# Optimization experiments

Hardware: AMD Instinct MI355X
Metric: run time of the kernel (lower is better)

## Reference

```python
"""One inference step of a hybrid chunk-causal streaming encoder (1 layer).

Layer (pre-norm, adaLN-conditioned, single mixer sub-layer):
  shift, scale, gate = silu(c) @ w_ada + b_ada
  h = RMSNorm(x) * (1 + scale) + shift
  z = h @ w_in   (one combined projection, columns partitioned into
                  q | k | v | attn SiLU gate | conv GLU input | conv SiLU gate | merge gates)
  branch A: sliding-window GQA (16 q heads, 4 kv heads, head_dim 64, rotary) with
            learned per-head sinks; frame in chunk j reads all frames of chunks j-2..j
  branch B: Conformer conv module: GLU -> causal depthwise conv (width 31) ->
            LayerNorm over channels -> swish -> pointwise projection
  each branch output * silu(own gate path) -> own projection to D_MODEL
  merged = sigmoid(gA) * pA + sigmoid(gB) * pB ; x = x + gate * (merged @ w_out)
Final RMSNorm.

Inputs:
  x_prompt (BATCH, SEQ, D_MODEL), x_sample (DEC_BATCH, DEC_SEQ, D_MODEL)
  c_prompt (BATCH, D_MODEL), c_sample (DEC_BATCH, D_MODEL)
  cache_k, cache_v (DEPTH, DEC_BATCH, WIN_CACHE, N_KV_HEADS, HEAD_DIM)  rotary-applied keys / values
     of the newest WIN_CACHE = min(WINDOW, PAST_LEN) cached frames
  state_conv (DEPTH, DEC_BATCH, CONV_WIDTH-1, CONV_DIM)  last GLU outputs (depthwise conv input)
Returns the tuple
  (y_prompt (BATCH, SEQ, D_MODEL),
   y_sample (DEC_BATCH, DEC_SEQ, D_MODEL),
   new_k_prompt (DEPTH, BATCH, WIN_CACHE, N_KV_HEADS, HEAD_DIM),
   new_v_prompt (DEPTH, BATCH, WIN_CACHE, N_KV_HEADS, HEAD_DIM),
   new_conv_prompt (DEPTH, BATCH, CONV_WIDTH-1, CONV_DIM),
   new_k_sample (DEPTH, DEC_BATCH, WIN_CACHE, N_KV_HEADS, HEAD_DIM),
   new_v_sample (DEPTH, DEC_BATCH, WIN_CACHE, N_KV_HEADS, HEAD_DIM),
   new_conv_sample (DEPTH, DEC_BATCH, CONV_WIDTH-1, CONV_DIM))
"""
import jax, jax.numpy as jnp
from jax import lax

D_MODEL = 2048
BATCH = 8
SEQ = 4096
DEPTH = 1
DEC_BATCH = 32
DEC_SEQ = 32
PAST_LEN = 1024

CHUNK = 64
N_HEADS = 16
N_KV_HEADS = 4
HEAD_DIM = 64
GROUP = N_HEADS // N_KV_HEADS
ATTN_DIM = N_HEADS * HEAD_DIM
KV_DIM = N_KV_HEADS * HEAD_DIM
WINDOW = 128
WIN_CHUNKS = WINDOW // CHUNK
CONV_DIM = 1024
CONV_WIDTH = 31
ROPE_THETA = 10000.0
RMS_EPS = 1e-6
LN_EPS = 1e-5
NEG_INF = -1e30

Q_END = ATTN_DIM
K_END = Q_END + KV_DIM
V_END = K_END + KV_DIM
GA_END = V_END + ATTN_DIM
CU_END = GA_END + 2 * CONV_DIM
GB_END = CU_END + CONV_DIM
IN_DIM = GB_END + 2 * D_MODEL
IN_SPLITS = (Q_END, K_END, V_END, GA_END, CU_END, GB_END)


def _rmsnorm(x, g):
    x32 = x.astype(jnp.float32)
    y = x32 * lax.rsqrt(jnp.mean(x32 * x32, axis=-1, keepdims=True) + RMS_EPS)
    return (y * g.astype(jnp.float32)).astype(x.dtype)


def _rope(x, pos):
    half = HEAD_DIM // 2
    inv = ROPE_THETA ** (-2.0 * jnp.arange(half, dtype=jnp.float32) / HEAD_DIM)
    ang = pos.astype(jnp.float32)[:, None] * inv[None, :]
    cos = jnp.cos(ang)[None, :, None, :]
    sin = jnp.sin(ang)[None, :, None, :]
    x1 = x[..., :half].astype(jnp.float32)
    x2 = x[..., half:].astype(jnp.float32)
    out = jnp.concatenate([x1 * cos - x2 * sin, x2 * cos + x1 * sin], axis=-1)
    return out.astype(x.dtype)


def _in_proj(x, c, norm_g, w_ada, b_ada, w_in, pos):
    mod = jax.nn.silu(c) @ w_ada + b_ada
    shift, scale, gate = jnp.split(mod[:, None, :], 3, axis=-1)
    h = _rmsnorm(x, norm_g) * (1 + scale) + shift
    z = h @ w_in
    q, k, v, ga, cu, gb, mg = jnp.split(z, IN_SPLITS, axis=-1)
    b, t, _ = x.shape
    q = _rope(q.reshape(b, t, N_HEADS, HEAD_DIM), pos)
    k = _rope(k.reshape(b, t, N_KV_HEADS, HEAD_DIM), pos)
    v = v.reshape(b, t, N_KV_HEADS, HEAD_DIM)
    u = cu[..., :CONV_DIM] * jax.nn.sigmoid(cu[..., CONV_DIM:])
    return q, k, v, ga, u, gb, mg, gate


def _attend(q, k, v, mask, sinks):
    s = jnp.einsum('...qkgd,...skd->...kgqs', q, k,
                   preferred_element_type=jnp.float32) * (HEAD_DIM ** -0.5)
    if mask is not None:
        s = jnp.where(mask, s, NEG_INF)
    sink = sinks.astype(jnp.float32).reshape(N_KV_HEADS, GROUP)[:, :, None, None]
    m = jnp.maximum(jnp.max(s, axis=-1, keepdims=True), sink)
    e = jnp.exp(s - m)
    p = e / (jnp.sum(e, axis=-1, keepdims=True) + jnp.exp(sink - m))
    return jnp.einsum('...kgqs,...skd->...qkgd', p.astype(v.dtype), v)


def _band_attention(q, k, v, sinks):
    b, s = q.shape[0], q.shape[1]
    nc = s // CHUNK
    qc = q.reshape(b, nc, CHUNK, N_KV_HEADS, GROUP, HEAD_DIM)
    kc = k.reshape(b, nc, CHUNK, N_KV_HEADS, HEAD_DIM)
    vc = v.reshape(b, nc, CHUNK, N_KV_HEADS, HEAD_DIM)
    padw = ((0, 0), (WIN_CHUNKS, 0), (0, 0), (0, 0), (0, 0))
    kp = jnp.pad(kc, padw)
    vp = jnp.pad(vc, padw)
    kb = jnp.concatenate([kp[:, i:i + nc] for i in range(WIN_CHUNKS + 1)], axis=2)
    vb = jnp.concatenate([vp[:, i:i + nc] for i in range(WIN_CHUNKS + 1)], axis=2)
    src = jnp.arange(nc)[:, None] - WIN_CHUNKS + jnp.arange(WIN_CHUNKS + 1)[None, :]
    valid = jnp.repeat(src >= 0, CHUNK, axis=1)
    mask = valid[:, None, None, None, :]
    o = _attend(qc, kb, vb, mask, sinks)
    return o.reshape(b, s, ATTN_DIM)


def _conv_branch(u_ctx, w_dw, b_dw, ln_g, ln_b):
    y = lax.conv_general_dilated(u_ctx, w_dw[:, None, :], window_strides=(1,),
                                 padding='VALID',
                                 dimension_numbers=('NWC', 'WIO', 'NWC'),
                                 feature_group_count=CONV_DIM) + b_dw
    y32 = y.astype(jnp.float32)
    mu = jnp.mean(y32, axis=-1, keepdims=True)
    var = jnp.mean(jnp.square(y32 - mu), axis=-1, keepdims=True)
    yn = (y32 - mu) * lax.rsqrt(var + LN_EPS) * ln_g.astype(jnp.float32) + ln_b.astype(jnp.float32)
    return jax.nn.silu(yn).astype(u_ctx.dtype)


def _out_proj(x, attn_o, conv_o, ga, gb, mg, gate, w_proj_a, w_proj_b, w_out):
    pa = (attn_o * jax.nn.silu(ga)) @ w_proj_a
    pb = (conv_o * jax.nn.silu(gb)) @ w_proj_b
    merged = jax.nn.sigmoid(mg[..., :D_MODEL]) * pa + jax.nn.sigmoid(mg[..., D_MODEL:]) * pb
    return x + gate * (merged @ w_out)


def setup_inputs(seed: int = 0) -> dict:
    key = jax.random.key(seed)
    ks = jax.random.split(key, 20)
    f32 = jnp.float32
    win_cache = min(WINDOW, PAST_LEN)
    nrm = lambda k, shp, s: jax.random.normal(k, shp, f32) * s
    return {
        "x_prompt": nrm(ks[0], (BATCH, SEQ, D_MODEL), 1.0),
        "x_sample": nrm(ks[1], (DEC_BATCH, DEC_SEQ, D_MODEL), 1.0),
        "c_prompt": nrm(ks[2], (BATCH, D_MODEL), 1.0),
        "c_sample": nrm(ks[3], (DEC_BATCH, D_MODEL), 1.0),
        "cache_k": nrm(ks[4], (DEPTH, DEC_BATCH, win_cache, N_KV_HEADS, HEAD_DIM), 1.0),
        "cache_v": nrm(ks[5], (DEPTH, DEC_BATCH, win_cache, N_KV_HEADS, HEAD_DIM), 1.0),
        "state_conv": nrm(ks[6], (DEPTH, DEC_BATCH, CONV_WIDTH - 1, CONV_DIM), 0.5),
        "norm_g": 1.0 + nrm(ks[7], (DEPTH, D_MODEL), 0.02),
        "w_ada": nrm(ks[8], (DEPTH, D_MODEL, 3 * D_MODEL), 0.5 * D_MODEL ** -0.5),
        "b_ada": nrm(ks[9], (DEPTH, 3 * D_MODEL), 0.02),
        "w_in": nrm(ks[10], (DEPTH, D_MODEL, IN_DIM), D_MODEL ** -0.5),
        "sinks": nrm(ks[11], (DEPTH, N_HEADS), 1.0),
        "w_dw": nrm(ks[12], (DEPTH, CONV_WIDTH, CONV_DIM), CONV_WIDTH ** -0.5),
        "b_dw": nrm(ks[13], (DEPTH, CONV_DIM), 0.02),
        "ln_g": 1.0 + nrm(ks[14], (DEPTH, CONV_DIM), 0.02),
        "ln_b": nrm(ks[15], (DEPTH, CONV_DIM), 0.02),
        "w_proj_a": nrm(ks[16], (DEPTH, ATTN_DIM, D_MODEL), ATTN_DIM ** -0.5),
        "w_proj_b": nrm(ks[17], (DEPTH, CONV_DIM, D_MODEL), CONV_DIM ** -0.5),
        "w_out": nrm(ks[18], (DEPTH, D_MODEL, D_MODEL), D_MODEL ** -0.5),
        "final_g": 1.0 + nrm(ks[19], (D_MODEL,), 0.02),
    }


def reference(x_prompt, x_sample, c_prompt, c_sample, cache_k, cache_v, state_conv,
              norm_g, w_ada, b_ada, w_in, sinks, w_dw, b_dw, ln_g, ln_b,
              w_proj_a, w_proj_b, w_out, final_g):
    seq = x_prompt.shape[1]
    dec_seq = x_sample.shape[1]
    n_win = cache_k.shape[2]
    pos_p = jnp.arange(seq)
    pos_s = PAST_LEN + jnp.arange(dec_seq)
    xp, xs = x_prompt, x_sample
    kp_l, vp_l, cp_l, ks_l, vs_l, cs_l = [], [], [], [], [], []
    for l in range(DEPTH):
        q, k, v, ga, u, gb, mg, gate = _in_proj(xp, c_prompt, norm_g[l], w_ada[l], b_ada[l], w_in[l], pos_p)
        attn_o = _band_attention(q, k, v, sinks[l])
        u_ctx = jnp.pad(u, ((0, 0), (CONV_WIDTH - 1, 0), (0, 0)))
        conv_o = _conv_branch(u_ctx, w_dw[l], b_dw[l], ln_g[l], ln_b[l])
        xp = _out_proj(xp, attn_o, conv_o, ga, gb, mg, gate, w_proj_a[l], w_proj_b[l], w_out[l])
        kp_l.append(k[:, -n_win:])
        vp_l.append(v[:, -n_win:])
        cp_l.append(u[:, -(CONV_WIDTH - 1):])
        q, k, v, ga, u, gb, mg, gate = _in_proj(xs, c_sample, norm_g[l], w_ada[l], b_ada[l], w_in[l], pos_s)
        k_all = jnp.concatenate([cache_k[l], k], axis=1)
        v_all = jnp.concatenate([cache_v[l], v], axis=1)
        qs = q.reshape(q.shape[0], dec_seq, N_KV_HEADS, GROUP, HEAD_DIM)
        attn_o = _attend(qs, k_all, v_all, None, sinks[l]).reshape(q.shape[0], dec_seq, ATTN_DIM)
        u_ctx = jnp.concatenate([state_conv[l], u], axis=1)
        conv_o = _conv_branch(u_ctx, w_dw[l], b_dw[l], ln_g[l], ln_b[l])
        xs = _out_proj(xs, attn_o, conv_o, ga, gb, mg, gate, w_proj_a[l], w_proj_b[l], w_out[l])
        ks_l.append(k_all[:, -n_win:])
        vs_l.append(v_all[:, -n_win:])
        cs_l.append(u_ctx[:, -(CONV_WIDTH - 1):])
    y_prompt = _rmsnorm(xp, final_g)
    y_sample = _rmsnorm(xs, final_g)
    new_k_prompt = jnp.stack(kp_l)
    new_v_prompt = jnp.stack(vp_l)
    new_conv_prompt = jnp.stack(cp_l)
    new_k_sample = jnp.stack(ks_l)
    new_v_sample = jnp.stack(vs_l)
    new_conv_sample = jnp.stack(cs_l)
    return (y_prompt, y_sample, new_k_prompt, new_v_prompt, new_conv_prompt, new_k_sample, new_v_sample, new_conv_sample)
```

## Files before the change

### kernel.hip

```cpp
#include <hip/hip_runtime.h>
#include <cstdio>
#include <cstdint>

#define GAS __attribute__((address_space(1)))
#define LAS __attribute__((address_space(3)))
typedef unsigned short bf16_t;
typedef short bf16x8 __attribute__((ext_vector_type(8)));
typedef short s16x4 __attribute__((ext_vector_type(4)));
typedef float f32x2 __attribute__((ext_vector_type(2)));
typedef float f32x4 __attribute__((ext_vector_type(4)));
typedef float f32x16 __attribute__((ext_vector_type(16)));
typedef unsigned u32x2 __attribute__((ext_vector_type(2)));
typedef unsigned u32x4 __attribute__((ext_vector_type(4)));
typedef int i32x4 __attribute__((ext_vector_type(4)));
typedef int i32x8 __attribute__((ext_vector_type(8)));

constexpr int DM = 2048, NB_P = 8, SEQ = 4096, NB_S = 32, SEQ_S = 32, PAST = 1024;
constexpr int MP = NB_P * SEQ, MS = NB_S * SEQ_S, M = MP + MS;
constexpr int NQ = 1024, NKV = 256, CD = 1024, IN_DIM = 9728, NMG = 4096;
constexpr int NMOD = 40, MOD_N = 3 * DM, KS_ADA = 8;
constexpr int CW = 31, HIST = 30, WIN = 128;
constexpr float RMS_EPS = 1e-6f, LN_EPS = 1e-5f;
constexpr float LOG2E = 1.4426950408889634f;
constexpr float W8_SCALE = 32.0f, MG8_SCALE = 8.0f, A8_SCALE = 16.0f;
constexpr int PK_H8 = 2048, PK_W8 = 2048, PK_A12 = 1024, PK_WAB = 1024, PK_WO = 2048, PK_MG = 2048 + 128;
constexpr float QSCALE = 0.125f * LOG2E;

constexpr size_t OY = 0;
constexpr size_t OK_P = (size_t)M * DM;
constexpr size_t OV_P = OK_P + (size_t)NB_P * WIN * NKV;
constexpr size_t OC_P = OV_P + (size_t)NB_P * WIN * NKV;
constexpr size_t OK_S = OC_P + (size_t)NB_P * HIST * CD;
constexpr size_t OV_S = OK_S + (size_t)NB_S * WIN * NKV;
constexpr size_t OC_S = OV_S + (size_t)NB_S * WIN * NKV;
constexpr size_t OUT_TOTAL = OC_S + (size_t)NB_S * HIST * CD;

constexpr size_t MiB = 1u << 20;
constexpr size_t WS_CTL = 0, CTL_ZERO_BYTES = 1 * MiB;
constexpr size_t WS_GATE = 1 * MiB;
constexpr size_t WS_ROPE_C = 1 * MiB + 512 * 1024, WS_ROPE_S = 2 * MiB;
constexpr size_t WS_RSS = 8 * MiB;
constexpr size_t WS_PART = 8 * MiB;
constexpr size_t WS_WIN = 24 * MiB;
constexpr size_t WS_WA = 62 * MiB, WS_WB = 66 * MiB, WS_WO = 70 * MiB;
constexpr size_t WS_H = 80 * MiB;
constexpr size_t WS_Q = 212 * MiB;
constexpr size_t WS_K = 278 * MiB, WS_V = 295 * MiB;
constexpr size_t WS_SGA = 312 * MiB, WS_U = 378 * MiB, WS_SGB = 444 * MiB;
constexpr size_t WS_YPRE = WS_SGA;
static_assert(WS_U == WS_SGA + (size_t)66 * MiB && WS_SGB == WS_U + (size_t)66 * MiB, "YPRE overlay");
constexpr size_t WS_SMG = 510 * MiB;
constexpr size_t WS_A2 = 774 * MiB;
constexpr size_t WS_UH = 840 * MiB;
constexpr size_t WS_ZROW = 842 * MiB;
constexpr size_t WS_UX = 842 * MiB + 65536;
constexpr size_t WS_HG = 4 * MiB;
constexpr size_t WS_A1 = 843 * MiB;
constexpr size_t WS_W8 = 881 * MiB;
constexpr size_t WS_H8 = 902 * MiB;
constexpr size_t WS_END = 973 * MiB;
static_assert(WS_A1 + (size_t)M * PK_A12 <= WS_W8 && WS_W8 + (size_t)IN_DIM * PK_W8 <= WS_H8 && WS_H8 + (size_t)M * PK_H8 <= WS_END && WS_A2 + (size_t)M * PK_A12 <= WS_UH, "ws map 4");
static_assert(WS_WA + (size_t)DM * PK_WAB <= WS_WB && WS_WB + (size_t)DM * PK_WAB <= WS_WO && WS_WO + (size_t)DM * PK_WO <= WS_H, "ws map 5");
static_assert(WS_RSS + (size_t)M * 64 * 4 <= WS_WIN && WS_PART + (size_t)KS_ADA * NMOD * MOD_N * 4 <= WS_WIN && WS_WIN + (size_t)IN_DIM * DM * 2 <= WS_WA, "ws map 1");
static_assert(WS_H + (size_t)M * DM * 2 <= WS_Q && WS_Q + (size_t)M * NQ * 2 <= WS_K && WS_K + (size_t)M * NKV * 2 <= WS_V && WS_V + (size_t)M * NKV * 2 <= WS_SGA, "ws map 2");
static_assert(WS_SMG + (size_t)M * NMG * 2 <= WS_A2 && WS_A2 + (size_t)M * CD * 2 <= WS_UH, "ws map 3");
constexpr int CW_TMO = 0, CW_CODE = 1, CW_BAR = 4096;

constexpr int RING_OFF = 0, RING_BYTES = 131072;
constexpr int LDSCTL_OFF = 144384, MISC_OFF = LDSCTL_OFF + 320;
constexpr int LDS_BYTES = 147456;
constexpr int NWAVES = 8;

#define LDS_WAIT() asm volatile("s_waitcnt lgkmcnt(0)" ::: "memory")
#define VM_WAIT() asm volatile("s_waitcnt vmcnt(0)" ::: "memory")
__device__ __forceinline__ unsigned cvt_pk_bf16(float lo, float hi) { unsigned r; asm volatile("v_cvt_pk_bf16_f32 %0, %1, %2" : "=v"(r) : "v"(lo), "v"(hi)); return r; }
__device__ __forceinline__ float bf_lo(unsigned u) { return __uint_as_float(u << 16); }
__device__ __forceinline__ float bf_hi(unsigned u) { return __uint_as_float(u & 0xffff0000u); }
__device__ __forceinline__ float fast_sigmoid(float x) { return __builtin_amdgcn_rcpf(1.0f + __builtin_amdgcn_exp2f(-LOG2E * x)); }
__device__ __forceinline__ u32x4 pack8(f32x4 a, f32x4 b) { u32x4 w; w.x = cvt_pk_bf16(a[0], a[1]); w.y = cvt_pk_bf16(a[2], a[3]); w.z = cvt_pk_bf16(b[0], b[1]); w.w = cvt_pk_bf16(b[2], b[3]); return w; }
__device__ __forceinline__ float sat8(float x) { return __builtin_amdgcn_fmed3f(x, -448.0f, 448.0f); }
__device__ __forceinline__ int cvt2_fp8(float a, float b, int old, bool hi) { return hi ? __builtin_amdgcn_cvt_pk_fp8_f32(sat8(a), sat8(b), old, true) : __builtin_amdgcn_cvt_pk_fp8_f32(sat8(a), sat8(b), old, false); }
__device__ __forceinline__ u32x2 pack8_fp8(f32x4 a, f32x4 b) { int w0 = cvt2_fp8(a[0], a[1], 0, false); w0 = cvt2_fp8(a[2], a[3], w0, true);
    int w1 = cvt2_fp8(b[0], b[1], 0, false); w1 = cvt2_fp8(b[2], b[3], w1, true); u32x2 r; r.x = (unsigned)w0; r.y = (unsigned)w1; return r; }
__device__ __forceinline__ float wave_sum(float v) {
#pragma unroll
    for (int o = 1; o < 64; o <<= 1) v += __shfl_xor(v, o);
    return v;
}

namespace pg8 {
constexpr int BM = 256, BK = 64, HALF = 128, HTB = HALF * BK * 2, STAGE_BYTES = 8 * HTB, NXCD = 8, WGM = 8;
__host__ __device__ __forceinline__ int lds_byte(int r, int c) { const int st = (r >> 4) * 2 + (c >> 5), rr = r & 15, cc = c & 31, ob = rr * 64 + cc * 2; return st * 1024 + (ob ^ (((ob >> 9) & 1) << 5)); }
__host__ __device__ __forceinline__ void stage_rc(int b, int& R, int& C) { const int st = b / 1024, sb = b % 1024, swz = sb ^ (((sb >> 9) & 1) << 5); R = (st >> 1) * 16 + swz / 64; C = (st & 1) * 32 + (swz % 64) / 2; }
__host__ __device__ __forceinline__ int perm32(int rho) { const int n = rho >> 4, i = rho & 15; return 8 * (i >> 2) + 4 * n + (i & 3); }

__host__ __device__ __forceinline__ int lds_byte8(int r, int cb) { const int st = (r >> 4) * 2 + (cb >> 6), ob = (r & 15) * 64 + (cb & 63); return st * 1024 + (ob ^ (((ob >> 9) & 1) << 4)); }
__host__ __device__ __forceinline__ void stage_rc8(int b, int& R, int& CB) { const int st = b / 1024, sb = b % 1024, swz = sb ^ (((sb >> 9) & 1) << 4); R = (st >> 1) * 16 + swz / 64; CB = (st & 1) * 64 + swz % 64; }
struct Unit { int pm, pn, sel, qm; };
struct Gemm { const void* A0; const void* A1; const void* B0; const void* B1; int K; int pitchA = 0, pitchB = 0; };

struct Order {
    int nM, nN, nwg, G, c, pair, vcu, qtail, wgm, pmode = 0, nM2 = 0, nN2 = 0, nM3 = 0, nN3 = 0, cut = 0, nb = 0;
    __device__ __forceinline__ void init(int M_, int N_, int G_, int c_, int pair_, int vcu_, int qtail_, int wgm_) { wgm = wgm_; nM = M_ / BM; nN = N_ / BM; nwg = nM * nN; G = G_; c = c_; pair = pair_; vcu = vcu_;
        qtail = (qtail_ && (nwg % G_) != 0 && (nwg % G_) * 4 <= G_) ? 1 : 0; }
    __device__ __forceinline__ void init_inproj(int mode, int G_, int c_, int vcu_, int wgm_, int nb_) { wgm = wgm_; G = G_; c = c_; pair = 0; vcu = vcu_; qtail = 0; pmode = mode;
        nM = 8; nN = mode == 3 ? 2 : 36; nM2 = 4; nN2 = mode == 3 ? 10 : 28; nM3 = mode == 3 ? 1 : 120; nN3 = mode == 3 ? 8 : 38; nwg = nM * nN + nM2 * nN2 + nM3 * nN3;
        nb = nb_; cut = 0; if (nb_ > 0) { const int rest = nwg - 2 * (G_ - nb_); cut = rest > 0 ? (rest + G_ - 1) / G_ : 0; } }
    __device__ __forceinline__ bool next(int i, Unit& u) const {
        const int ii = pair ? (i >> 1) : i;
        long L = (long)ii * G + c; u.qm = 15;
        if (nb > 0 && ii >= cut) { if (c < nb) return false; L = (long)cut * G + (long)(ii - cut) * (G - nb) + (c - nb); }
        if (qtail && ii == nwg / G) { L = (long)ii * G + (vcu >> 2); u.qm = 1 << (vcu & 3); if ((vcu >> 2) >= nwg % G) return false; }
        if (L >= nwg) return false;
        asm volatile("" : "+s"(u.qm));
        int wgid = (int)L; { const int q = nwg / NXCD, r = nwg % NXCD, xcd = wgid % NXCD, off = wgid / NXCD; wgid = (xcd < r ? xcd * (q + 1) : r * (q + 1) + (xcd - r) * q) + off; }
        int rM = nM, rN = nN, rect = 0;
        if (pmode >= 3 && wgid >= nM * nN) { wgid -= nM * nN; rM = nM2; rN = nN2; rect = 1; if (wgid >= nM2 * nN2) { wgid -= nM2 * nN2; rM = nM3; rN = nN3; rect = 2; } }
        const int nig = wgm * rN, gid = wgid / nig, fm = gid * wgm, gsz = (rM - fm) < wgm ? (rM - fm) : wgm;
        int pm = fm + ((wgid % nig) % gsz), pn = (wgid % nig) / gsz;
        u.sel = pair ? (i & 1) : 0;
        if (pmode == 3) {
            if (rect == 0) { pm = 16 * pm + 15; pn += 4; } else if (rect == 1) { pm += 128; pn = pn < 2 ? 4 + pn : 8 + pn; } else { pn += 10; u.sel = 1; }
        } else if (pmode == 4) {
            if (rect == 0) { pm = 16 * pm + 15; pn = pn < 4 ? pn : 2 + pn; } else if (rect == 1) { pm += 128; pn = pn < 4 ? pn : (pn < 8 ? 2 + pn : 10 + pn); } else pm += pm / 15;
        }
        u.pm = pm; u.pn = pn;
        return true;
    }
};

template <class Epi, bool ALIGN_EPI, bool SP2, bool FP8 = false>
__device__ __forceinline__ void gemm_phase(LAS unsigned char* lds, const Gemm g, const Order& S, const Epi& E) {
    const int tid = threadIdx.x, wid = __builtin_amdgcn_readfirstlane(tid >> 6), lane = tid & 63, wr = wid >> 2, wc = wid & 3, fr = lane & 15, fq = lane >> 4;
    const int K = g.K, PB = FP8 ? K : 2 * K, nt = PB / 128; const int KPA = (FP8 && g.pitchA) ? g.pitchA : K, KPB = (FP8 && g.pitchB) ? g.pitchB : K;
    unsigned voffA[2], voffB[2];
#pragma unroll
    for (int i = 0; i < 2; ++i) { int R, C; if constexpr (FP8) { stage_rc8(tid * 16 + i * 8192, R, C); } else { stage_rc(tid * 16 + i * 8192, R, C); }
        const int Rb = Epi::PERM ? ((R & ~31) + perm32(R & 31)) : R;
        if constexpr (FP8) { voffA[i] = (unsigned)(R * KPA + C); voffB[i] = (unsigned)(Rb * KPB + C); } else { voffA[i] = (unsigned)(R * K + C) * 2u; voffB[i] = (unsigned)(Rb * K + C) * 2u; } }
    const size_t kstep = (size_t)128;
    const size_t hstepA = (size_t)HALF * (FP8 ? KPA : PB), hstepB = (size_t)HALF * (FP8 ? KPB : PB);
    const size_t tstepA = 2 * hstepA, tstepB = 2 * hstepB;
    const unsigned ldsw = (unsigned)wid * 1024u;
    const int aoff = FP8 ? lds_byte8(wr * 64 + fr, fq * 32) : lds_byte(wr * 64 + fr, fq * 8), boff = FP8 ? lds_byte8(wc * 32 + fr, fq * 32) : lds_byte(wc * 32 + fr, fq * 8);
    const int aoff1 = FP8 ? lds_byte8(wr * 64 + fr, fq * 32 + 16) : 0, boff1 = FP8 ? lds_byte8(wc * 32 + fr, fq * 32 + 16) : 0;
#define PG8_SA(b, h) (((b) * 2 + (h)) * HTB)
#define PG8_SB(b, h) ((4 + (b) * 2 + (h)) * HTB)
#define PG8_STAGE(bufoff, gbase, voff) do { _Pragma("unroll") for (int _i = 0; _i < 2; ++_i) \
        __builtin_amdgcn_global_load_lds((const unsigned*)((const char*)(gbase) + (voff)[_i]), (LAS unsigned*)(lds + (bufoff) + ldsw + _i * 8192), 16, 0, 0); } while (0)
#define PG8_LDA(dst, b, h) do { _Pragma("unroll") for (int m = 0; m < 4; ++m) _Pragma("unroll") for (int k = 0; k < 2; ++k) dst[m][k] = *(const LAS bf16x8*)(lds + PG8_SA(b, h) + (FP8 ? (k ? aoff1 : aoff) : aoff + k * 1024) + m * 2048); } while (0)
#define PG8_LDB(dst, b, h) do { _Pragma("unroll") for (int n = 0; n < 2; ++n) _Pragma("unroll") for (int k = 0; k < 2; ++k) dst[n][k] = *(const LAS bf16x8*)(lds + PG8_SB(b, h) + (FP8 ? (k ? boff1 : boff) : boff + k * 1024) + n * 2048); } while (0)
#define PG8_CAT8(x) __builtin_shufflevector(__builtin_bit_cast(i32x4, (x)[0]), __builtin_bit_cast(i32x4, (x)[1]), 0, 1, 2, 3, 4, 5, 6, 7)
#define PG8_MMA(ai, bj, At, Bt) do { if (!(cur.qm & (1 << (2 * (ai) + (bj))))) break; __builtin_amdgcn_s_setprio(1); _Pragma("unroll") for (int m = 0; m < 4; ++m) _Pragma("unroll") for (int n = 0; n < 2; ++n) { \
        if constexpr (FP8) acc[ai][bj][m][n] = __builtin_amdgcn_mfma_scale_f32_16x16x128_f8f6f4(PG8_CAT8(Bt[n]), PG8_CAT8(At[m]), acc[ai][bj][m][n], 0, 0, 0, 0x7F7F7F7F, 0, 0x7F7F7F7F); \
        else { _Pragma("unroll") for (int k = 0; k < 2; ++k) acc[ai][bj][m][n] = __builtin_amdgcn_mfma_f32_16x16x32_bf16(Bt[n][k], At[m][k], acc[ai][bj][m][n], 0, 0, 0); } } __builtin_amdgcn_s_setprio(0); } while (0)
#define PG8_WAIT_V(n) asm volatile("s_waitcnt vmcnt(" #n ")" ::: "memory")
#define PG8_WAIT_L(n) asm volatile("s_waitcnt lgkmcnt(" #n ")" ::: "memory")
#define PG8_WAIT_V8X(first) do { if ((first) && nepi >= 46) PG8_WAIT_V(54); else if ((first) && nepi >= 30) PG8_WAIT_V(38); else if ((first) && nepi >= 14) PG8_WAIT_V(22); else if ((first) && nepi >= 6) PG8_WAIT_V(14); else PG8_WAIT_V(8); } while (0)
#define PG8_BAR __builtin_amdgcn_s_barrier()
#define PG8_SCHED __builtin_amdgcn_sched_barrier(0)
    Unit cur, nxt; int ui = 0, nepi = 0;
    if (!S.next(0, cur)) return;
    f32x4 acc[2][2][4][2];
#pragma unroll
    for (int a = 0; a < 2; ++a)
#pragma unroll
        for (int b = 0; b < 2; ++b)
#pragma unroll
            for (int m = 0; m < 4; ++m)
#pragma unroll
                for (int n = 0; n < 2; ++n) acc[a][b][m][n] = (f32x4){0.f, 0.f, 0.f, 0.f};
    bf16x8 At[4][2], B0[2][2], B1[2][2];
    const char* cA = (const char*)(cur.sel ? g.A1 : g.A0) + (size_t)cur.pm * tstepA; const char* cB = (const char*)(cur.sel ? g.B1 : g.B0) + (size_t)cur.pn * tstepB;
    if constexpr (SP2) {
        PG8_STAGE(PG8_SB(0, 0), cB, voffB); PG8_STAGE(PG8_SB(0, 1), cB + hstepB, voffB); PG8_STAGE(PG8_SA(0, 0), cA, voffA); PG8_STAGE(PG8_SA(0, 1), cA + hstepA, voffA);
        if (wr == 1) PG8_BAR;
        PG8_WAIT_V(2); PG8_BAR;
        PG8_STAGE(PG8_SB(1, 0), cB + kstep, voffB); PG8_STAGE(PG8_SA(1, 0), cA + kstep, voffA); PG8_STAGE(PG8_SB(1, 1), cB + hstepB + kstep, voffB);
        PG8_WAIT_V(6); PG8_BAR;
    } else {
        PG8_STAGE(PG8_SB(0, 0), cB, voffB); PG8_STAGE(PG8_SA(0, 0), cA, voffA); PG8_STAGE(PG8_SB(0, 1), cB + hstepB, voffB); PG8_STAGE(PG8_SA(0, 1), cA + hstepA, voffA);
        if (wr == 1) PG8_BAR;
        PG8_WAIT_V(4); PG8_BAR;
        PG8_STAGE(PG8_SB(1, 0), cB + kstep, voffB); PG8_STAGE(PG8_SA(1, 0), cA + kstep, voffA); PG8_STAGE(PG8_SB(1, 1), cB + hstepB + kstep, voffB);
        PG8_WAIT_V(6); PG8_BAR;
    }
    for (;;) {
        const bool has_next = S.next(ui + 1, nxt);
        const char* nA = has_next ? (const char*)(nxt.sel ? g.A1 : g.A0) + (size_t)nxt.pm * tstepA : cA; const char* nB = has_next ? (const char*)(nxt.sel ? g.B1 : g.B0) + (size_t)nxt.pn * tstepB : cB;
        for (int t = 0; t < nt; t += 2) {
            const bool last = (t == nt - 2);
            const char* a1 = cA + (size_t)(t + 1) * kstep;
            const char* a2 = last ? nA : cA + (size_t)(t + 2) * kstep; const char* b2 = last ? nB : cB + (size_t)(t + 2) * kstep;
            const char* a3 = a2 + kstep; const char* b3 = b2 + kstep;
            if constexpr (SP2) {
            PG8_LDB(B0, 0, 0); PG8_LDB(B1, 0, 1); PG8_SCHED; PG8_LDA(At, 0, 0); PG8_STAGE(PG8_SA(1, 1), a1 + hstepA, voffA);
            PG8_WAIT_V8X(t == 0); PG8_WAIT_L(0); PG8_BAR; PG8_MMA(0, 0, At, B0); PG8_MMA(0, 1, At, B1); PG8_BAR; PG8_SCHED;
            PG8_LDA(At, 0, 1); PG8_STAGE(PG8_SB(0, 0), b2, voffB); PG8_STAGE(PG8_SB(0, 1), b2 + hstepB, voffB); PG8_STAGE(PG8_SA(0, 0), a2, voffA);
            PG8_WAIT_V8X(t == 0); PG8_WAIT_L(0); PG8_BAR; PG8_MMA(1, 0, At, B0); PG8_MMA(1, 1, At, B1); PG8_BAR; PG8_SCHED;
            PG8_LDB(B0, 1, 0); PG8_LDB(B1, 1, 1); PG8_SCHED; PG8_LDA(At, 1, 0); PG8_STAGE(PG8_SA(0, 1), a2 + hstepA, voffA);
            PG8_WAIT_V(8); PG8_WAIT_L(0); PG8_BAR; PG8_MMA(0, 0, At, B0); PG8_MMA(0, 1, At, B1); PG8_BAR; PG8_SCHED;
            PG8_LDA(At, 1, 1); PG8_STAGE(PG8_SB(1, 0), b3, voffB); PG8_STAGE(PG8_SB(1, 1), b3 + hstepB, voffB); PG8_STAGE(PG8_SA(1, 0), a3, voffA);
            PG8_WAIT_V(8); PG8_WAIT_L(0); PG8_BAR; PG8_MMA(1, 0, At, B0); PG8_MMA(1, 1, At, B1); PG8_BAR; PG8_SCHED;
            } else {
            PG8_LDB(B0, 0, 0); PG8_SCHED; PG8_LDA(At, 0, 0); PG8_STAGE(PG8_SA(1, 1), a1 + hstepA, voffA);
            PG8_WAIT_L(8); PG8_BAR; PG8_WAIT_L(0); PG8_MMA(0, 0, At, B0); PG8_BAR; PG8_SCHED;
            PG8_LDB(B1, 0, 1); PG8_STAGE(PG8_SB(0, 0), b2, voffB);
            PG8_BAR; PG8_WAIT_L(0); PG8_MMA(0, 1, At, B1); PG8_BAR;
            PG8_LDA(At, 0, 1); PG8_STAGE(PG8_SA(0, 0), a2, voffA);
            PG8_BAR; PG8_WAIT_L(0); PG8_MMA(1, 0, At, B0); PG8_BAR; PG8_SCHED;
            PG8_STAGE(PG8_SB(0, 1), b2 + hstepB, voffB);
            PG8_WAIT_V(6); PG8_BAR; PG8_MMA(1, 1, At, B1); PG8_BAR;
            PG8_LDB(B0, 1, 0); PG8_SCHED; PG8_LDA(At, 1, 0); PG8_STAGE(PG8_SA(0, 1), a2 + hstepA, voffA);
            PG8_WAIT_L(8); PG8_BAR; PG8_WAIT_L(0); PG8_MMA(0, 0, At, B0); PG8_BAR; PG8_SCHED;
            PG8_LDB(B1, 1, 1); PG8_STAGE(PG8_SB(1, 0), b3, voffB);
            PG8_BAR; PG8_WAIT_L(0); PG8_MMA(0, 1, At, B1); PG8_BAR;
            PG8_LDA(At, 1, 1); PG8_STAGE(PG8_SA(1, 0), a3, voffA);
            PG8_BAR; PG8_WAIT_L(0); PG8_MMA(1, 0, At, B0); PG8_BAR; PG8_SCHED;
            PG8_STAGE(PG8_SB(1, 1), b3 + hstepB, voffB);
            PG8_WAIT_V(6); PG8_BAR; PG8_MMA(1, 1, At, B1); PG8_BAR;
            }
        }
        if constexpr (ALIGN_EPI) { if (wr == 0) PG8_BAR; }
        const bool keep = E(acc, cur, wr, wc, fr, fq); nepi = Epi::nvm(cur);
        if (!has_next) break;
        if (!keep) {
#pragma unroll
        for (int a = 0; a < 2; ++a)
#pragma unroll
            for (int b = 0; b < 2; ++b)
#pragma unroll
                for (int m = 0; m < 4; ++m)
#pragma unroll
                    for (int n = 0; n < 2; ++n) acc[a][b][m][n] = (f32x4){0.f, 0.f, 0.f, 0.f};
        }
        cur = nxt; cA = nA; cB = nB; ++ui;
        if constexpr (ALIGN_EPI) { if (wr == 1) PG8_BAR; }
    }
    PG8_WAIT_V(0);
    if constexpr (!ALIGN_EPI) { if (wr == 0) PG8_BAR; }
    PG8_BAR;
#undef PG8_SA
#undef PG8_SB
#undef PG8_STAGE
#undef PG8_LDA
#undef PG8_LDB
#undef PG8_MMA
#undef PG8_CAT8
#undef PG8_WAIT_V
#undef PG8_WAIT_L
#undef PG8_WAIT_V8X
#undef PG8_BAR
#undef PG8_SCHED
}
}

template <bool F8> struct Epi1 {
    static constexpr bool PERM = true;
    bf16_t *Qb, *Kb, *Vb, *SGA, *U, *SGB, *SMG; const float* ropec; const float* ropes; bf16_t* UX;
    static constexpr float asc = F8 ? 1.0f / W8_SCALE : 1.0f;
    static __device__ __forceinline__ int nvm(const pg8::Unit& u) { return (u.pn >= 10 && u.pn < 18) ? 6 : 14; }
    __device__ __forceinline__ bool operator()(f32x4 (&acc)[2][2][4][2], const pg8::Unit& u, int wr, int wc, int fr, int fq) const {
        const int pn = u.pn, pm = u.pm;
        int rt = wr * 64 + fr;
        asm volatile("" : "+v"(rt));
        if (F8 ? pn < 5 : pn == 4) {
            const bool isq = pn < 4;
            const int head = isq ? (4 * pn + wc) : wc;
            const int ldc = isq ? NQ : NKV; const float sc = (isq ? QSCALE : 1.0f) * asc;
            GAS bf16_t* st = (GAS bf16_t*)(isq ? Qb : Kb) + ((size_t)pm * 256 + rt) * ldc + head * 64 + 8 * fq;
            const bool samp = pm >= 128;
            const GAS float* rc = (const GAS float*)ropec + (size_t)(samp ? PAST + fr : ((pm & 15) << 8) + rt) * 32 + 8 * fq;
            const GAS float* rs = (const GAS float*)ropes + (size_t)(samp ? PAST + fr : ((pm & 15) << 8) + rt) * 32 + 8 * fq;
            const int tstep = samp ? 0 : 1;
            f32x4 cs[2][4];
#define EPI1_LOAD(g, buf) do { const int o_ = samp ? ((g) & 1) * 16 * 32 : 0; cs[buf][0] = *(const GAS f32x4*)(rc + o_); cs[buf][1] = *(const GAS f32x4*)(rc + o_ + 4); cs[buf][2] = *(const GAS f32x4*)(rs + o_); cs[buf][3] = *(const GAS f32x4*)(rs + o_ + 4); \
            rc += tstep * (((g) & 3) == 3 ? 80 : 16) * 32; rs += tstep * (((g) & 3) == 3 ? 80 : 16) * 32; asm volatile("" : "+v"(rc), "+v"(rs)); } while (0)
            EPI1_LOAD(0, 0);
#pragma unroll
            for (int g = 0; g < 8; ++g) {
                if (g + 1 < 8) EPI1_LOAD(g + 1, (g + 1) & 1);
                const int ai = g >> 2, m = g & 3;
                const f32x4 c0 = cs[g & 1][0], c1 = cs[g & 1][1], s0 = cs[g & 1][2], s1 = cs[g & 1][3];
                const f32x4 x10 = acc[ai][0][m][0], x11 = acc[ai][0][m][1], x20 = acc[ai][1][m][0], x21 = acc[ai][1][m][1];
                const f32x4 o10 = (x10 * c0 - x20 * s0) * sc, o11 = (x11 * c1 - x21 * s1) * sc, o20 = (x20 * c0 + x10 * s0) * sc, o21 = (x21 * c1 + x11 * s1) * sc;
                *(GAS u32x4*)st = pack8(o10, o11); *(GAS u32x4*)(st + 32) = pack8(o20, o21);
                st += ((g & 3) == 3 ? 80 : 16) * ldc; asm volatile("" : "+v"(st));
            }
#undef EPI1_LOAD
        } else if (pn >= 10 && pn < 18) {
            GAS bf16_t* st = (GAS bf16_t*)((!F8 && u.sel) ? UX : U) + ((size_t)pm * 256 + rt) * CD + (pn - 10) * 128 + wc * 32 + 8 * fq;
#pragma unroll
            for (int g = 0; g < 8; ++g) {
                const int ai = g >> 2, m = g & 3;
                f32x4 v0 = acc[ai][0][m][0], v1 = acc[ai][0][m][1]; const f32x4 g0 = acc[ai][1][m][0], g1 = acc[ai][1][m][1];
#pragma unroll
                for (int i = 0; i < 4; ++i) { v0[i] *= asc * fast_sigmoid(g0[i] * asc); v1[i] *= asc * fast_sigmoid(g1[i] * asc); }
                *(GAS u32x4*)st = pack8(v0, v1);
                st += ((g & 3) == 3 ? 80 : 16) * CD; asm volatile("" : "+v"(st));
            }
        } else if (F8 && pn >= 22) {
            GAS bf16_t* st = (GAS bf16_t*)SMG + ((size_t)pm * 256 + rt) * DM + (pn - 22) * 128 + wc * 32 + 8 * fq;
            const float nl2 = -LOG2E * asc;
#pragma unroll
            for (int g = 0; g < 8; ++g) {
                const int ai = g >> 2, m = g & 3;
                f32x4 r0, r1, b0, b1; const f32x4 a0 = acc[ai][0][m][0], a1 = acc[ai][0][m][1], g0 = acc[ai][1][m][0], g1 = acc[ai][1][m][1];
#pragma unroll
                for (int i = 0; i < 4; ++i) {
                    const float ea0 = 1.0f + __builtin_amdgcn_exp2f(fminf(nl2 * a0[i], 40.f)), eb0 = 1.0f + __builtin_amdgcn_exp2f(fminf(nl2 * g0[i], 40.f));
                    const float ea1 = 1.0f + __builtin_amdgcn_exp2f(fminf(nl2 * a1[i], 40.f)), eb1 = 1.0f + __builtin_amdgcn_exp2f(fminf(nl2 * g1[i], 40.f));
                    b0[i] = __builtin_amdgcn_rcpf(eb0); r0[i] = eb0 * __builtin_amdgcn_rcpf(ea0); b1[i] = __builtin_amdgcn_rcpf(eb1); r1[i] = eb1 * __builtin_amdgcn_rcpf(ea1);
                }
                *(GAS u32x4*)st = pack8(r0, r1); *(GAS u32x4*)(st + (size_t)M * DM) = pack8(b0, b1);
                st += ((g & 3) == 3 ? 80 : 16) * DM; asm volatile("" : "+v"(st));
            }
        } else {
            bf16_t* d0; int ldc, ct, mode;
            if (!F8 || pn == 5) { d0 = Vb; ldc = NKV; ct = 0; mode = 0; }
            else if (pn < 10) { d0 = SGA; ldc = NQ; ct = pn - 6; mode = 1; }
            else { d0 = SGB; ldc = CD; ct = pn - 18; mode = 1; }
            GAS bf16_t* st = (GAS bf16_t*)d0 + ((size_t)pm * 256 + rt) * ldc + ct * 256 + wc * 32 + 8 * fq;
#pragma unroll
            for (int g = 0; g < 8; ++g) {
                const int ai = g >> 2, m = g & 3;
#pragma unroll
                for (int bj = 0; bj < 2; ++bj) {
                    f32x4 v0 = acc[ai][bj][m][0], v1 = acc[ai][bj][m][1];
                    v0 *= asc; v1 *= asc;
                    if (mode != 0) {
#pragma unroll
                        for (int i = 0; i < 4; ++i) { v0[i] *= fast_sigmoid(v0[i]); v1[i] *= fast_sigmoid(v1[i]); }
                    }
                    *(GAS u32x4*)(st + bj * 128) = pack8(v0, v1);
                }
                st += ((g & 3) == 3 ? 80 : 16) * ldc; asm volatile("" : "+v"(st));
            }
        }
        return false;
    }
};
struct Epi2 {
    static constexpr bool PERM = true;
    static __device__ __forceinline__ int nvm(const pg8::Unit& u) { return (u.sel != 0 && u.qm == 15) ? 30 : 14; }
    bf16_t* MG; const bf16_t* SMG;
    __device__ __forceinline__ bool operator()(f32x4 (&acc)[2][2][4][2], const pg8::Unit& u, int wr, int wc, int fr, int fq) const {
        const int rt = wr * 64 + fr; const int c0 = u.pn * 256 + wc * 32 + 8 * fq;
        const bool fin = u.sel != 0;
        const GAS bf16_t* ls = (const GAS bf16_t*)SMG + (fin ? (size_t)M * DM : 0) + ((size_t)u.pm * 256 + rt) * DM + c0;
        GAS unsigned char* st = (GAS unsigned char*)MG + ((size_t)u.pm * 256 + rt) * PK_MG + c0;
        constexpr int DEPTH = 4;
        u32x4 sg[DEPTH][2];
#define EPI2_LOAD(g, buf) do { sg[buf][0] = *(const GAS u32x4*)ls; sg[buf][1] = *(const GAS u32x4*)(ls + 128); ls += (((g) & 3) == 3 ? 80 : 16) * DM; asm volatile("" : "+v"(ls)); } while (0)
#pragma unroll
        for (int g = 0; g < DEPTH - 1; ++g) EPI2_LOAD(g, g);
#pragma unroll
        for (int g = 0; g < 8; ++g) {
            if (g + DEPTH - 1 < 8) EPI2_LOAD(g + DEPTH - 1, (g + DEPTH - 1) % DEPTH);
            const int ai = g >> 2, m = g & 3;
#pragma unroll
            for (int bj = 0; bj < 2; ++bj) {
                const u32x4 s4 = sg[g % DEPTH][bj];
                f32x4 v0 = acc[ai][bj][m][0], v1 = acc[ai][bj][m][1];
                v0[0] *= bf_lo(s4.x); v0[1] *= bf_hi(s4.x); v0[2] *= bf_lo(s4.y); v0[3] *= bf_hi(s4.y);
                v1[0] *= bf_lo(s4.z); v1[1] *= bf_hi(s4.z); v1[2] *= bf_lo(s4.w); v1[3] *= bf_hi(s4.w);
                if (fin) { if (u.qm & (1 << (2 * ai + bj))) *(GAS u32x2*)(st + bj * 128) = pack8_fp8(v0 * (MG8_SCALE / (A8_SCALE * W8_SCALE)), v1 * (MG8_SCALE / (A8_SCALE * W8_SCALE))); }
                else { acc[ai][bj][m][0] = v0; acc[ai][bj][m][1] = v1; }
            }
            st += ((g & 3) == 3 ? 80 : 16) * PK_MG; asm volatile("" : "+v"(st));
        }
#undef EPI2_LOAD
        return !fin;
    }
};
struct Epi3 {
    static constexpr bool PERM = true;
    static __device__ __forceinline__ int nvm(const pg8::Unit& u) { return u.qm == 15 ? 14 : 2; }
    const float* gate; bf16_t* ybr;
    __device__ __forceinline__ bool operator()(f32x4 (&acc)[2][2][4][2], const pg8::Unit& u, int wr, int wc, int fr, int fq) const {
        const int rt = wr * 64 + fr; const int c0 = u.pn * 256 + wc * 32 + 8 * fq;
        const bool samp = u.pm >= 128;
        const GAS float* gb = (const GAS float*)gate + (size_t)(samp ? NB_P + (u.pm - 128) * 8 + 2 * wr : (u.pm >> 4)) * DM + c0;
        GAS bf16_t* sy = (GAS bf16_t*)ybr + ((size_t)u.pm * 256 + rt) * DM + c0;
        f32x4 gv[4];
#define EPI3_GATE(g) do { const GAS float* gp_ = gb + (samp ? (4 * ((g) >> 2) + (((g) & 3) >> 1)) * DM : 0); _Pragma("unroll") for (int q_ = 0; q_ < 4; ++q_) gv[q_] = *(const GAS f32x4*)(gp_ + (q_ >> 1) * 128 + (q_ & 1) * 4) * (1.0f / (W8_SCALE * MG8_SCALE)); } while (0)
        EPI3_GATE(0);
#pragma unroll
        for (int g = 0; g < 8; ++g) {
            if (g > 0 && (g & 1) == 0 && samp) EPI3_GATE(g);
            const int ai = g >> 2, m = g & 3;
#pragma unroll
            for (int bj = 0; bj < 2; ++bj)
                if (u.qm & (1 << (2 * ai + bj))) *(GAS u32x4*)(sy + bj * 128) = pack8(gv[2 * bj] * acc[ai][bj][m][0], gv[2 * bj + 1] * acc[ai][bj][m][1]);
            sy += ((g & 3) == 3 ? 80 : 16) * DM; asm volatile("" : "+v"(sy));
        }
#undef EPI3_GATE
        return false;
    }
};

typedef GAS unsigned gu32;
#define RLX_AGENT __ATOMIC_RELAXED, __HIP_MEMORY_SCOPE_AGENT
#define XB_TMO      128
#define XB_XCNT(j)  (256  + 64 * (j))
#define XB_XSUB(j)  (1280 + 64 * (j))
#define XB_XGEN(j)  (2304 + 64 * (j))
#define XB_TOP      3328
#define XB_TOPGEN   3392
#define XCD_BAR_WORDS 3456
#define XB_SPIN_CAP (1u << 18)
__device__ __forceinline__ unsigned xb_ld(unsigned* p)              { return __hip_atomic_load(p, __ATOMIC_RELAXED, __HIP_MEMORY_SCOPE_AGENT); }
__device__ __forceinline__ unsigned xb_add(unsigned* p, unsigned v) { return __hip_atomic_fetch_add(p, v, __ATOMIC_RELAXED, __HIP_MEMORY_SCOPE_AGENT); }
__device__ __forceinline__ unsigned xb_xcc_id() { return (unsigned)__builtin_amdgcn_s_getreg((3 << 11) | 20) & 0xFu; }
#define XB_SPIN(cond, bar) do { unsigned _sp = 0; while (cond) { __builtin_amdgcn_s_sleep(1); \
    if ((++_sp & 255u) == 0u) { if (xb_ld(&(bar)[XB_TMO])) break; if (_sp > XB_SPIN_CAP) { atomicAdd(&(bar)[XB_TMO], 1u); break; } } } } while (0)
struct XcdBarrier { unsigned* bar; unsigned x; volatile LAS unsigned* st; };
__device__ __forceinline__ XcdBarrier xcd_barrier_post(unsigned* bar, volatile LAS unsigned* st) {
    XcdBarrier b; b.bar = bar; b.x = xb_xcc_id(); b.st = st;
    if (threadIdx.x == 0) (void)xb_add(&bar[XB_XCNT(b.x)], 1u);
    return b;
}
__device__ __forceinline__ void xcd_barrier_complete(unsigned* bar, unsigned x, unsigned& nloc, unsigned& nx) {
    const unsigned G = gridDim.x * gridDim.y * gridDim.z;
    unsigned sum, cnt, mine, sp = 0u;
    for (;;) {
        sum = 0u; cnt = 0u; mine = 0u;
#pragma unroll
        for (unsigned j = 0; j < 16; ++j) { const unsigned c = xb_ld(&bar[XB_XCNT(j)]); sum += c; cnt += (c > 0u) ? 1u : 0u; mine = (j == x) ? c : mine; }
        if (sum == G) break;
        __builtin_amdgcn_s_sleep(1);
        if ((++sp & 255u) == 0u) { if (xb_ld(&bar[XB_TMO])) break; if (sp > XB_SPIN_CAP) { atomicAdd(&bar[XB_TMO], 1u); break; } }
    }
    nloc = mine > 0u ? mine : 1u; nx = cnt > 0u ? cnt : 1u;
}
__device__ __forceinline__ void xcd_barrier(const XcdBarrier& b) {
    asm volatile("s_waitcnt vmcnt(0)" ::: "memory");
    __syncthreads();
    if (threadIdx.x == 0) {
        unsigned* bar = b.bar;
        __builtin_amdgcn_s_waitcnt(0);
        unsigned nloc = b.st[0], nx = b.st[1];
        if (nloc == 0u) { xcd_barrier_complete(bar, b.x, nloc, nx); b.st[0] = nloc; b.st[1] = nx; }
        const unsigned old = xb_add(&bar[XB_XSUB(b.x)], 1u);
        const unsigned gen = old / nloc;
        if (old + 1u == (gen + 1u) * nloc) {
            __builtin_amdgcn_fence(__ATOMIC_RELEASE, "agent");
            asm volatile("s_waitcnt vmcnt(0)" ::: "memory");
            const unsigned og = xb_add(&bar[XB_TOP], 1u);
            const unsigned tg = og / nx;
            if (og + 1u == (tg + 1u) * nx) xb_add(&bar[XB_TOPGEN], 1u);
            else XB_SPIN(xb_ld(&bar[XB_TOPGEN]) == tg, bar);
            __builtin_amdgcn_fence(__ATOMIC_ACQUIRE, "agent");
            xb_add(&bar[XB_XGEN(b.x)], 1u);
            asm volatile("s_waitcnt vmcnt(0)" ::: "memory");
        } else {
            XB_SPIN(xb_ld(&bar[XB_XGEN(b.x)]) == gen, bar);
            __builtin_amdgcn_fence(__ATOMIC_ACQUIRE, "agent");
            asm volatile("s_waitcnt vmcnt(0)" ::: "memory");
        }
    }
    __syncthreads();
}

struct Frame {
    LAS unsigned char* lds;
    int tid, lane, wave, vcu, G;
    const float *xp, *xs, *cp, *cs, *cache_k, *cache_v, *state_conv, *norm_g, *w_ada, *b_ada, *w_in, *sinks, *w_dw, *b_dw, *ln_g, *ln_b, *w_pa, *w_pb, *w_out, *final_g;
    float* out;
    float *gate, *ropec, *ropes, *rss, *part;
    unsigned char *W8, *H8;
    bf16_t *Win_t, *Wa_t, *Wb_t, *Wo_t, *H, *Qb, *Kb, *Vb, *SGA, *U, *SGB, *SMG, *A1, *A2, *UH, *ZROW, *UX, *HG;
};

__constant__ double INV_FREQ[32] = {1.0, 0.7498942093324559, 0.5623413251903491, 0.4216965034285822, 0.31622776601683794, 0.23713737056616552, 0.1778279410038923, 0.1333521432163324,
    0.1, 0.07498942093324558, 0.05623413251903491, 0.042169650342858224, 0.03162277660168379, 0.023713737056616554, 0.01778279410038923, 0.01333521432163324,
    0.01, 0.007498942093324558, 0.005623413251903491, 0.004216965034285823, 0.0031622776601683794, 0.0023713737056616554, 0.0017782794100389228, 0.001333521432163324,
    0.001, 0.0007498942093324559, 0.0005623413251903491, 0.00042169650342858224, 0.00031622776601683794, 0.00023713737056616554, 0.00017782794100389227, 0.0001333521432163324};

__host__ __device__ __forceinline__ bool tile_w8(int tile) { return true; }
__host__ __device__ __forceinline__ bool tile_wb(int tile) { return tile == 4 || tile == 5 || (tile >= 10 && tile < 18); }
__device__ __forceinline__ int colmap(int n) {
    const int tile = n >> 8, j = n & 255, bj = j >> 7, x = j & 127;
    if (tile < 4) return (4 * tile + (x >> 5)) * 64 + bj * 32 + (x & 31);
    if (tile == 4) return NQ + (x >> 5) * 64 + bj * 32 + (x & 31);
    if (tile >= 10 && tile < 18) return 2560 + bj * 1024 + 128 * (tile - 10) + x;
    if (tile >= 22) return 5632 + bj * DM + 128 * (tile - 22) + x;
    return n;
}
struct TrBlk { f32x4 a, b, c, d, e, f, g, h; };
__device__ __forceinline__ void tr_load(const float* W, int N, int k0, int n0s, int lane, TrBlk& v) {
    const GAS float* p = (const GAS float*)W + (size_t)(k0 + (lane >> 3)) * N + n0s + 4 * (lane & 7);
    v.a = *(const GAS f32x4*)p; v.b = *(const GAS f32x4*)(p + (size_t)8 * N); v.c = *(const GAS f32x4*)(p + (size_t)16 * N); v.d = *(const GAS f32x4*)(p + (size_t)24 * N);
    v.e = *(const GAS f32x4*)(p + (size_t)32 * N); v.f = *(const GAS f32x4*)(p + (size_t)40 * N); v.g = *(const GAS f32x4*)(p + (size_t)48 * N); v.h = *(const GAS f32x4*)(p + (size_t)56 * N);
}
__device__ __forceinline__ void tr_scatter(const TrBlk& v, LAS float* scr, int lane) {
    LAS float* q = scr + (lane >> 3) * 33 + 4 * (lane & 7);
#define TR_PUT(x, i) do { q[(8 * (i)) * 33] = (x)[0]; q[(8 * (i)) * 33 + 1] = (x)[1]; q[(8 * (i)) * 33 + 2] = (x)[2]; q[(8 * (i)) * 33 + 3] = (x)[3]; } while (0)
    TR_PUT(v.a, 0); TR_PUT(v.b, 1); TR_PUT(v.c, 2); TR_PUT(v.d, 3); TR_PUT(v.e, 4); TR_PUT(v.f, 5); TR_PUT(v.g, 6); TR_PUT(v.h, 7);
#undef TR_PUT
    LDS_WAIT(); asm volatile("" ::: "memory");
}
__device__ __forceinline__ void transpose_item(int K, bf16_t* WT, int k0, int n0d, LAS float* scr, int lane) {
    const int c = lane & 7;
#pragma unroll
    for (int j = 0; j < 4; ++j) { const int n = (lane >> 3) + 8 * j; const LAS float* s = scr + (8 * c) * 33 + n;
        u32x4 o; o.x = cvt_pk_bf16(s[0 * 33], s[1 * 33]); o.y = cvt_pk_bf16(s[2 * 33], s[3 * 33]); o.z = cvt_pk_bf16(s[4 * 33], s[5 * 33]); o.w = cvt_pk_bf16(s[6 * 33], s[7 * 33]);
        *(GAS u32x4*)(WT + (size_t)(n0d + n) * K + k0 + 8 * c) = o; }
    LDS_WAIT(); asm volatile("" ::: "memory");
}

__device__ __forceinline__ void transpose_item8(int KPITCH, unsigned char* WT, int k0, int n0d, float scale, LAS float* scr, int lane) {
#pragma unroll
    for (int j = 0; j < 2; ++j) { const int cid = lane + 64 * j, n = cid >> 2, c = cid & 3; const LAS float* sp = scr + (16 * c) * 33 + n;
        f32x4 a, b, c4, d;
#pragma unroll
        for (int i = 0; i < 4; ++i) { a[i] = sp[i * 33] * scale; b[i] = sp[(4 + i) * 33] * scale; c4[i] = sp[(8 + i) * 33] * scale; d[i] = sp[(12 + i) * 33] * scale; }
        const u32x2 lo = pack8_fp8(a, b), hi = pack8_fp8(c4, d);
        *(GAS u32x4*)(WT + (size_t)(n0d + n) * KPITCH + k0 + 16 * c) = (u32x4){lo.x, lo.y, hi.x, hi.y}; }
    LDS_WAIT(); asm volatile("" ::: "memory");
}

__device__ __forceinline__ void p0_prologue(Frame& F) {
    LAS float* scr = (LAS float*)(F.lds + RING_OFF + F.wave * 16384);
    const int gw = F.vcu * NWAVES + F.wave, NGW = F.G * NWAVES, lane = F.lane;
    {
        const int n31 = lane & 31, kh = lane >> 5;
        for (int it = gw; it < KS_ADA * (MOD_N / 32); it += NGW) {
            const int ks = it / (MOD_N / 32), nb = it % (MOD_N / 32), n = nb * 32 + n31;
            f32x16 acc0, acc1;
#pragma unroll
            for (int r = 0; r < 16; ++r) { acc0[r] = 0.f; acc1[r] = 0.f; }
            constexpr int NHF = DM / KS_ADA / 64;
            static_assert(NHF % 2 == 0, "adaLN k chunks come in pairs");
            float wb[NHF][32], cv[NMOD];
            const GAS float* wp = (const GAS float*)F.w_ada + (size_t)(ks * (DM / KS_ADA) + 8 * kh) * MOD_N + n;
            const GAS float* cpp_ = (const GAS float*)F.cp + ks * (DM / KS_ADA) + lane; const GAS float* csp_ = (const GAS float*)F.cs + ks * (DM / KS_ADA) + lane;
#define ADA_LOADW(buf_) do { _Pragma("unroll") for (int kp_ = 0; kp_ < 32; ++kp_) { wb[buf_][kp_] = *wp; wp += ((kp_ & 7) == 7 ? 9 : 1) * MOD_N; asm volatile("" : "+v"(wp)); } } while (0)
#define ADA_LOADC() do { _Pragma("unroll") for (int r_ = 0; r_ < NMOD; ++r_) cv[r_] = (r_ < NB_P) ? cpp_[r_ * DM] : csp_[(r_ - NB_P) * DM]; cpp_ += 64; csp_ += 64; asm volatile("" : "+v"(cpp_), "+v"(csp_)); } while (0)
#define ADA_STAGE() do { _Pragma("unroll") for (int r_ = 0; r_ < NMOD; ++r_) scr[lane * 41 + r_] = cv[r_] * fast_sigmoid(cv[r_]); LDS_WAIT(); asm volatile("" ::: "memory"); } while (0)
#define ADA_MMA(buf_) do { _Pragma("unroll") for (int s_ = 0; s_ < 4; ++s_) { u32x4 a0_, a1_, b_; \
                    _Pragma("unroll") for (int i_ = 0; i_ < 4; ++i_) { const LAS float* sp_ = scr + (16 * s_ + 8 * kh + 2 * i_) * 41 + n31; \
                        a0_[i_] = cvt_pk_bf16(sp_[0], sp_[41]); a1_[i_] = n31 < 8 ? cvt_pk_bf16(sp_[32], sp_[41 + 32]) : 0u; b_[i_] = cvt_pk_bf16(wb[buf_][8 * s_ + 2 * i_], wb[buf_][8 * s_ + 2 * i_ + 1]); } \
                    acc0 = __builtin_amdgcn_mfma_f32_32x32x16_bf16(__builtin_bit_cast(bf16x8, a0_), __builtin_bit_cast(bf16x8, b_), acc0, 0, 0, 0); \
                    acc1 = __builtin_amdgcn_mfma_f32_32x32x16_bf16(__builtin_bit_cast(bf16x8, a1_), __builtin_bit_cast(bf16x8, b_), acc1, 0, 0, 0); } \
                LDS_WAIT(); asm volatile("" ::: "memory"); } while (0)
            ADA_LOADC();
#pragma unroll
            for (int hf = 0; hf < NHF; ++hf) ADA_LOADW(hf);
#pragma unroll
            for (int hf = 0; hf < NHF; ++hf) { ADA_STAGE(); if (hf + 1 < NHF) ADA_LOADC(); ADA_MMA(hf); }
#undef ADA_LOADW
#undef ADA_LOADC
#undef ADA_STAGE
#undef ADA_MMA
            GAS float* pp = (GAS float*)F.part + (size_t)ks * NMOD * MOD_N + n;
#pragma unroll
            for (int r = 0; r < 16; ++r) pp[(size_t)((r & 3) + 8 * (r >> 2) + 4 * kh) * MOD_N] = acc0[r];
#pragma unroll
            for (int r = 0; r < 4; ++r) pp[(size_t)(32 + r + 4 * kh) * MOD_N] = acc1[r];
        }
    }
}


__device__ __forceinline__ void p2_fill(Frame& F, int idx, int nfill) {
    LAS float* scr = (LAS float*)(F.lds + RING_OFF + F.wave * 16384);
    const int gw = idx * NWAVES + F.wave, NGW = nfill * NWAVES, lane = F.lane, tid = F.tid;
    constexpr int I_PA = (NQ / 64) * (DM / 32), I_PB = (CD / 64) * (DM / 32), I_WO = (DM / 64) * (DM / 32);
    {
        TrBlk v;
        const float* wpa_ = F.w_pa; const float* wpb_ = F.w_pb; const float* wo_ = F.w_out; asm volatile("" : "+s"(wpa_), "+s"(wpb_), "+s"(wo_));
#define P2F_SRC(it) ((it) < I_PA ? wpa_ : ((it) < I_PA + I_PB ? wpb_ : wo_))
#define P2F_REL(it) ((it) < I_PA ? (it) : ((it) < I_PA + I_PB ? (it) - I_PA : (it) - I_PA - I_PB))
        int it = gw; bool have = it < I_PA + I_PB + I_WO;
        if (have) { const int r = P2F_REL(it); tr_load(P2F_SRC(it), DM, 64 * (r / (DM / 32)), 32 * (r % (DM / 32)), lane, v); }
        while (have) {
            const int cur = it; it += NGW;
            tr_scatter(v, scr, lane);
            const bool nxt = it < I_PA + I_PB + I_WO;
            if (nxt) { const int r = P2F_REL(it); tr_load(P2F_SRC(it), DM, 64 * (r / (DM / 32)), 32 * (r % (DM / 32)), lane, v); }
            const int r = P2F_REL(cur), kb = r / (DM / 32), nb = r % (DM / 32);
            if (cur < I_PA) transpose_item8(PK_WAB, (unsigned char*)F.Wa_t, 64 * kb, 32 * nb, W8_SCALE, scr, lane);
            else if (cur < I_PA + I_PB) transpose_item8(PK_WAB, (unsigned char*)F.Wb_t, 64 * kb, 32 * nb, W8_SCALE, scr, lane);
            else transpose_item8(PK_WO, (unsigned char*)F.Wo_t, 64 * kb, 32 * nb, W8_SCALE, scr, lane);
            have = nxt;
        }
    }
    for (int bi = idx; bi < NMOD; bi += nfill) {
        const int k = 4 * tid;
        f32x4 a = *(const GAS f32x4*)(F.b_ada + 2 * DM + k);
#pragma unroll
        for (int ks = 0; ks < KS_ADA; ++ks) a += *(const GAS f32x4*)(F.part + ((size_t)ks * NMOD + bi) * MOD_N + 2 * DM + k);
        *(GAS f32x4*)(F.gate + (size_t)bi * DM + k) = a;
    }
    const int gt = idx * (NWAVES * 64) + tid, NGT = nfill * NWAVES * 64;
    for (int e = gt; e < 2 * NB_S * 96 * (NKV / 4); e += NGT) {
        const int which = e / (NB_S * 96 * (NKV / 4)), r = e % (NB_S * 96 * (NKV / 4)), b = r / (96 * (NKV / 4)), q = r % (96 * (NKV / 4));
        const float* src = (which ? F.cache_v : F.cache_k) + ((size_t)b * WIN + 32) * NKV + (size_t)q * 4;
        float* dst = F.out + (which ? OV_S : OK_S) + (size_t)b * WIN * NKV + (size_t)q * 4;
        *(GAS f32x4*)dst = *(const GAS f32x4*)src;
    }
    for (int e = gt; e < NB_S * HIST * CD / 4; e += NGT) { const f32x4 v = *(const GAS f32x4*)(F.state_conv + (size_t)e * 4); u32x2 w; w.x = cvt_pk_bf16(v[0], v[1]); w.y = cvt_pk_bf16(v[2], v[3]); *(GAS u32x2*)(F.UH + (size_t)e * 4) = w; }
    if (gt < CD / 2) *(GAS unsigned*)(F.ZROW + 2 * gt) = 0u;
}

__device__ __forceinline__ void p1_weights(Frame& F) {
    LAS float* scr = (LAS float*)(F.lds + RING_OFF + F.wave * 16384);
    const int gw = F.vcu * NWAVES + F.wave, NGW = F.G * NWAVES, lane = F.lane;
    constexpr int I_IN = (DM / 64) * (IN_DIM / 32);
    {
        constexpr int nblk = IN_DIM / 32;
        TrBlk v;
        int it = gw; bool have = it < I_IN;
        if (have) tr_load(F.w_in, IN_DIM, 64 * (it / nblk), colmap(32 * (it % nblk)), lane, v);
        while (have) {
            const int cur = it; it += NGW;
            tr_scatter(v, scr, lane);
            const bool nxt = it < I_IN;
            if (nxt) tr_load(F.w_in, IN_DIM, 64 * (it / nblk), colmap(32 * (it % nblk)), lane, v);
            const int kb = cur / nblk, nb = cur % nblk;
            if (tile_w8(nb >> 3)) transpose_item8(PK_W8, F.W8, 64 * kb, 32 * nb, W8_SCALE, scr, lane);
            if (tile_wb(nb >> 3)) transpose_item(DM, F.Win_t, 64 * kb, 32 * nb, scr, lane);
            have = nxt;
        }
    }
    const int gt = F.vcu * (NWAVES * 64) + F.tid, NGT = F.G * NWAVES * 64;
    for (int e = gt; e < SEQ * 32; e += NGT) {
        const int pos = e >> 5, d = e & 31;
        const double rev = (double)pos * INV_FREQ[d] * 0.15915494309189535;
        const float fr = (float)(rev - __builtin_floor(rev));
        *(GAS float*)(F.ropec + e) = __builtin_amdgcn_cosf(fr); *(GAS float*)(F.ropes + e) = __builtin_amdgcn_sinf(fr);
    }
}

__device__ __forceinline__ void p1_hrows(Frame& F) {
    LAS float* gs = (LAS float*)(F.lds + RING_OFF); LAS float* sh = gs + DM;
    const int tid = F.tid, lane = F.lane;
    constexpr int NU_P = MP / 64, NU = NU_P + NB_S;
    for (int it = F.vcu; it < NU; it += F.G) {
        const bool samp = it >= NU_P;
        const int bi = samp ? NB_P + (it - NU_P) : (it >> 6);
        const int nrows = samp ? 32 : 64;
        const bool outp = samp || ((it >> 2) & 15) == 15;
        const size_t row0 = samp ? (size_t)MP + (size_t)(it - NU_P) * 32 : (size_t)it * 64;
        const float* x0 = samp ? F.xs + (size_t)(it - NU_P) * 32 * DM : F.xp + (size_t)it * 64 * DM;
        __syncthreads();
        { const int k = 4 * tid;
          f32x4 s0 = *(const GAS f32x4*)(F.b_ada + k), s1 = *(const GAS f32x4*)(F.b_ada + DM + k);
#pragma unroll
          for (int ks = 0; ks < KS_ADA; ++ks) { const float* p = F.part + ((size_t)ks * NMOD + bi) * MOD_N + k; s0 += *(const GAS f32x4*)p; s1 += *(const GAS f32x4*)(p + DM); }
          const f32x4 g = *(const GAS f32x4*)(F.norm_g + k);
          *(LAS f32x4*)(sh + k) = s0; *(LAS f32x4*)(gs + k) = g * (s1 + 1.0f); }
        __syncthreads();
        for (int r = F.wave; r < nrows; r += 2 * NWAVES) {
            const GAS f32x4* xr = (const GAS f32x4*)(x0 + (size_t)r * DM) + 2 * lane;
            f32x4 v[2][8]; float s[2] = {0.f, 0.f};
#pragma unroll
            for (int h = 0; h < 2; ++h)
#pragma unroll
                for (int j = 0; j < 4; ++j) { v[h][2 * j] = xr[h * NWAVES * (DM / 4) + 128 * j]; v[h][2 * j + 1] = xr[h * NWAVES * (DM / 4) + 128 * j + 1]; }
#pragma unroll
            for (int h = 0; h < 2; ++h)
#pragma unroll
                for (int j = 0; j < 8; ++j) s[h] += (v[h][j][0] * v[h][j][0] + v[h][j][1] * v[h][j][1]) + (v[h][j][2] * v[h][j][2] + v[h][j][3] * v[h][j][3]);
#pragma unroll
            for (int h = 0; h < 2; ++h) {
                const float rstd = 1.0f / sqrtf(wave_sum(s[h]) * (1.0f / DM) + RMS_EPS);
                const size_t rowg = row0 + r + h * NWAVES; const bool gat = !samp && (rowg & (SEQ - 1)) >= SEQ - 32;
                GAS u32x4* og = (GAS u32x4*)(F.HG + ((rowg >> 12) * 32 + (rowg & 31)) * DM) + lane;
                GAS u32x4* o = (GAS u32x4*)(F.H + (row0 + r + h * NWAVES) * DM) + lane; GAS u32x2* o8 = (GAS u32x2*)(F.H8 + (row0 + r + h * NWAVES) * PK_H8) + lane;
#pragma unroll
                for (int j = 0; j < 4; ++j) {
                    const f32x4 g0 = *(const LAS f32x4*)(gs + 8 * lane + 512 * j), g1 = *(const LAS f32x4*)(gs + 8 * lane + 512 * j + 4), s0 = *(const LAS f32x4*)(sh + 8 * lane + 512 * j), s1 = *(const LAS f32x4*)(sh + 8 * lane + 512 * j + 4);
                    const f32x4 h0 = v[h][2 * j] * rstd * g0 + s0, h1 = v[h][2 * j + 1] * rstd * g1 + s1;
                    if (outp) { const u32x4 hb = pack8(h0, h1); o[64 * j] = hb; if (gat) og[64 * j] = hb; }
                    o8[64 * j] = pack8_fp8(h0, h1);
                }
            }
        }
    }
    __syncthreads();
}

constexpr int KS_OFF = 0, KS_STRIDE = 144, VT_OFF = 28672, VT_STRIDE = 392;
__device__ __forceinline__ void attn_unit(Frame& F, int unit) {
    const int tid = F.tid, lane = F.lane, wave = F.wave;
    const bool samp = unit >= NB_P * 64 * 4;
    int b, j, kvh;
    if (!samp) { kvh = unit & 3; j = (unit >> 2) & 63; b = unit >> 8; } else { const int u2 = unit - NB_P * 64 * 4; kvh = u2 & 3; b = u2 >> 2; j = 0; }
    const int j0 = j > 2 ? j - 2 : 0, nk = j - j0 + 1, ntile = samp ? 5 : 2 * nk;
    LAS unsigned char* lds = F.lds;
#pragma unroll
    for (int i = 0; i < 3; ++i) {
        const int idx = tid + 512 * i; const int key = idx >> 3, ch = idx & 7;
        if (idx < (samp ? 1280 : nk * 512)) {
            u32x4 kv, vv;
            if (samp && key < WIN) {
                const size_t co = (((size_t)b * WIN + key) * 4 + kvh) * 64 + ch * 8;
                kv = pack8(*(const GAS f32x4*)(F.cache_k + co), *(const GAS f32x4*)(F.cache_k + co + 4));
                vv = pack8(*(const GAS f32x4*)(F.cache_v + co), *(const GAS f32x4*)(F.cache_v + co + 4));
            } else {
                const size_t row = samp ? (size_t)MP + b * SEQ_S + (key - WIN) : (size_t)b * SEQ + j0 * 64 + key;
                kv = *(const GAS u32x4*)(F.Kb + row * NKV + kvh * 64 + ch * 8); vv = *(const GAS u32x4*)(F.Vb + row * NKV + kvh * 64 + ch * 8);
            }
            *(LAS u32x4*)(lds + KS_OFF + key * KS_STRIDE + ch * 16) = kv;
            LAS unsigned short* vt = (LAS unsigned short*)(lds + VT_OFF + (ch * 8) * VT_STRIDE) + key;
            vt[0 * (VT_STRIDE / 2)] = (unsigned short)(vv.x & 0xffffu); vt[1 * (VT_STRIDE / 2)] = (unsigned short)(vv.x >> 16);
            vt[2 * (VT_STRIDE / 2)] = (unsigned short)(vv.y & 0xffffu); vt[3 * (VT_STRIDE / 2)] = (unsigned short)(vv.y >> 16);
            vt[4 * (VT_STRIDE / 2)] = (unsigned short)(vv.z & 0xffffu); vt[5 * (VT_STRIDE / 2)] = (unsigned short)(vv.z >> 16);
            vt[6 * (VT_STRIDE / 2)] = (unsigned short)(vv.w & 0xffffu); vt[7 * (VT_STRIDE / 2)] = (unsigned short)(vv.w >> 16);
        }
    }
    __syncthreads();
    if (!samp || wave < 4) {
        const int g = samp ? wave : (wave >> 1), tok0 = samp ? 0 : 32 * (wave & 1);
        const int head = kvh * 4 + g, q = lane & 31, hi = lane >> 5;
        const size_t qrow = (samp ? (size_t)MP + b * SEQ_S : (size_t)b * SEQ + j * 64) + tok0 + q;
        bf16x8 qf[4];
#pragma unroll
        for (int ds = 0; ds < 4; ++ds) qf[ds] = *(const GAS bf16x8*)(F.Qb + qrow * NQ + head * 64 + 16 * ds + 8 * hi);
        const float sinkl = *(const GAS float*)(F.sinks + head) * LOG2E;
        f32x16 st[6];
#pragma unroll
        for (int t = 0; t < 6; ++t) {
#pragma unroll
            for (int r = 0; r < 16; ++r) st[t][r] = 0.f;
            if (t < ntile) {
#pragma unroll
                for (int ds = 0; ds < 4; ++ds) { const bf16x8 kf = *(const LAS bf16x8*)(lds + KS_OFF + (32 * t + q) * KS_STRIDE + (16 * ds + 8 * hi) * 2);
                    st[t] = __builtin_amdgcn_mfma_f32_32x32x16_bf16(kf, qf[ds], st[t], 0, 0, 0); }
            }
        }
        float mx = sinkl;
#pragma unroll
        for (int t = 0; t < 6; ++t) if (t < ntile) {
#pragma unroll
            for (int r = 0; r < 16; ++r) mx = fmaxf(mx, st[t][r]); }
        mx = fmaxf(mx, __shfl_xor(mx, 32));
        float l = 0.f;
#pragma unroll
        for (int t = 0; t < 6; ++t) if (t < ntile) {
#pragma unroll
            for (int r = 0; r < 16; ++r) { const float p = __builtin_amdgcn_exp2f(st[t][r] - mx); st[t][r] = p; l += p; } }
        l += __shfl_xor(l, 32); l += __builtin_amdgcn_exp2f(sinkl - mx);
        const float rl = 1.0f / l;
        f32x16 ot[2];
#pragma unroll
        for (int d0 = 0; d0 < 2; ++d0)
#pragma unroll
            for (int r = 0; r < 16; ++r) ot[d0][r] = 0.f;
#pragma unroll
        for (int t = 0; t < 6; ++t) if (t < ntile) {
#pragma unroll
            for (int s = 0; s < 2; ++s) {
                u32x4 pw; pw.x = cvt_pk_bf16(st[t][8 * s], st[t][8 * s + 1]); pw.y = cvt_pk_bf16(st[t][8 * s + 2], st[t][8 * s + 3]); pw.z = cvt_pk_bf16(st[t][8 * s + 4], st[t][8 * s + 5]); pw.w = cvt_pk_bf16(st[t][8 * s + 6], st[t][8 * s + 7]);
                const bf16x8 pb = __builtin_bit_cast(bf16x8, pw);
#pragma unroll
                for (int d0 = 0; d0 < 2; ++d0) {
                    const LAS unsigned char* vp = lds + VT_OFF + (32 * d0 + q) * VT_STRIDE + (32 * t + 16 * s + 4 * hi) * 2;
                    const s16x4 lo = *(const LAS s16x4*)vp, h4 = *(const LAS s16x4*)(vp + 16);
                    const bf16x8 vf = (bf16x8){lo[0], lo[1], lo[2], lo[3], h4[0], h4[1], h4[2], h4[3]};
                    ot[d0] = __builtin_amdgcn_mfma_f32_32x32x16_bf16(vf, pb, ot[d0], 0, 0, 0);
                }
            }
        }
#pragma unroll
        for (int d0 = 0; d0 < 2; ++d0)
#pragma unroll
            for (int rq = 0; rq < 4; ++rq) {
                const size_t off = qrow * NQ + head * 64 + 32 * d0 + 8 * rq + 4 * hi;
                const u32x2 g2 = *(const GAS u32x2*)(F.SGA + off);
                const float rs = rl * A8_SCALE;
                int w = cvt2_fp8(ot[d0][4 * rq] * rs * bf_lo(g2.x), ot[d0][4 * rq + 1] * rs * bf_hi(g2.x), 0, false);
                w = cvt2_fp8(ot[d0][4 * rq + 2] * rs * bf_lo(g2.y), ot[d0][4 * rq + 3] * rs * bf_hi(g2.y), w, true);
                *(GAS unsigned*)((GAS unsigned char*)F.A1 + off + qrow * (PK_A12 - NQ)) = (unsigned)w;
            }
    }
    __syncthreads();
}

constexpr int AB_K0 = 0, AB_V0 = 27648, AB_IMG = 53760, AB_OST = 107520, OST_STRIDE = 144;
static_assert(AB_OST + 8 * 32 * OST_STRIDE <= LDSCTL_OFF, "attention LDS map");
__device__ __forceinline__ void attn_prompt_loop(Frame& F) {
    constexpr int NP = NB_P * 64 * 4;
    const int tid = F.tid, lane = F.lane, wave = F.wave;
    const int q = lane & 31, hi = lane >> 5, g = wave >> 1, tok0 = 32 * (wave & 1);
    const int rr8 = lane >> 3, c8 = lane & 7;
    LAS unsigned char* ost = F.lds + AB_OST + wave * (32 * OST_STRIDE);
    u32x4 kreg[3], vreg[3], qn[4];
#define AT_ISSUE(un_) do { const int b_ = (un_) >> 8, j_ = ((un_) >> 2) & 63, kvh_ = (un_) & 3, j0_ = j_ > 2 ? j_ - 2 : 0, nk_ = j_ - j0_ + 1; \
        _Pragma("unroll") for (int i_ = 0; i_ < 3; ++i_) { const int idx_ = tid + 512 * i_; if (idx_ < nk_ * 512) { const size_t ro_ = ((size_t)b_ * SEQ + j0_ * 64 + (idx_ >> 3)) * NKV + kvh_ * 64 + (idx_ & 7) * 8; \
            kreg[i_] = *(const GAS u32x4*)(F.Kb + ro_); vreg[i_] = *(const GAS u32x4*)(F.Vb + ro_); } } \
        const size_t qo_ = ((size_t)b_ * SEQ + j_ * 64 + tok0 + rr8) * NQ + (kvh_ * 4 + g) * 64 + 8 * c8; \
        _Pragma("unroll") for (int i_ = 0; i_ < 4; ++i_) qn[i_] = *(const GAS u32x4*)(F.Qb + qo_ + (size_t)(8 * i_) * NQ); } while (0)
    int un = F.vcu, par = 0;
    if (un < NP) AT_ISSUE(un);
    for (; un < NP; un += F.G, par ^= 1) {
        const int b = un >> 8, j = (un >> 2) & 63, kvh = un & 3, j0 = j > 2 ? j - 2 : 0, nk = j - j0 + 1, ntile = 2 * nk;
        LAS unsigned char* lds = F.lds + par * AB_IMG;
#pragma unroll
        for (int i = 0; i < 3; ++i) {
            const int idx = tid + 512 * i; const int key = idx >> 3, ch = idx & 7;
            if (idx < nk * 512) {
                const u32x4 kv = kreg[i], vv = vreg[i];
                *(LAS u32x4*)(lds + AB_K0 + key * KS_STRIDE + ch * 16) = kv;
                LAS unsigned short* vt = (LAS unsigned short*)(lds + AB_V0 + (ch * 8) * VT_STRIDE) + key;
                vt[0 * (VT_STRIDE / 2)] = (unsigned short)(vv.x & 0xffffu); vt[1 * (VT_STRIDE / 2)] = (unsigned short)(vv.x >> 16);
                vt[2 * (VT_STRIDE / 2)] = (unsigned short)(vv.y & 0xffffu); vt[3 * (VT_STRIDE / 2)] = (unsigned short)(vv.y >> 16);
                vt[4 * (VT_STRIDE / 2)] = (unsigned short)(vv.z & 0xffffu); vt[5 * (VT_STRIDE / 2)] = (unsigned short)(vv.z >> 16);
                vt[6 * (VT_STRIDE / 2)] = (unsigned short)(vv.w & 0xffffu); vt[7 * (VT_STRIDE / 2)] = (unsigned short)(vv.w >> 16);
            }
        }
#pragma unroll
        for (int i = 0; i < 4; ++i) *(LAS u32x4*)(ost + (rr8 + 8 * i) * OST_STRIDE + c8 * 16) = qn[i];
        __syncthreads();
        bf16x8 qf[4];
#pragma unroll
        for (int ds = 0; ds < 4; ++ds) qf[ds] = *(const LAS bf16x8*)(ost + q * OST_STRIDE + (16 * ds + 8 * hi) * 2);
        if (un + F.G < NP) AT_ISSUE(un + F.G);
        const int head = kvh * 4 + g;
        const size_t orow = ((size_t)b * SEQ + j * 64 + tok0 + rr8) * NQ + head * 64 + 8 * c8;
        const size_t orow8 = ((size_t)b * SEQ + j * 64 + tok0 + rr8) * PK_A12 + head * 64 + 8 * c8;
        u32x4 sg[4];
#pragma unroll
        for (int i = 0; i < 4; ++i) sg[i] = *(const GAS u32x4*)(F.SGA + orow + (size_t)(8 * i) * NQ);
        const float sinkl = *(const GAS float*)(F.sinks + head) * LOG2E;
        f32x16 st[6], zacc;
#pragma unroll
        for (int r = 0; r < 16; ++r) zacc[r] = 0.f;
#pragma unroll
        for (int t = 0; t < 6; ++t) {
            st[t] = zacc;
            if (t < ntile) {
#pragma unroll
                for (int ds = 0; ds < 4; ++ds) { const bf16x8 kf = *(const LAS bf16x8*)(lds + AB_K0 + (32 * t + q) * KS_STRIDE + (16 * ds + 8 * hi) * 2);
                    st[t] = __builtin_amdgcn_mfma_f32_32x32x16_bf16(kf, qf[ds], ds == 0 ? zacc : st[t], 0, 0, 0); }
            }
        }
        float mx = sinkl;
#pragma unroll
        for (int t = 0; t < 6; ++t) if (t < ntile) {
            float m0 = fmaxf(fmaxf(st[t][0], st[t][1]), st[t][2]), m1 = fmaxf(fmaxf(st[t][3], st[t][4]), st[t][5]), m2 = fmaxf(fmaxf(st[t][6], st[t][7]), st[t][8]), m3 = fmaxf(fmaxf(st[t][9], st[t][10]), st[t][11]);
            m0 = fmaxf(fmaxf(m0, st[t][12]), st[t][13]); m1 = fmaxf(fmaxf(m1, st[t][14]), st[t][15]); m2 = fmaxf(fmaxf(m2, m3), mx); mx = fmaxf(fmaxf(m0, m1), m2); }
        mx = fmaxf(mx, __shfl_xor(mx, 32));
        float l = 0.f;
#pragma unroll
        for (int t = 0; t < 6; ++t) if (t < ntile) {
#pragma unroll
            for (int r = 0; r < 16; ++r) { const float p = __builtin_amdgcn_exp2f(st[t][r] - mx); st[t][r] = p; l += p; } }
        l += __shfl_xor(l, 32); l += __builtin_amdgcn_exp2f(sinkl - mx);
        const float rl = 1.0f / l;
        f32x16 ot[2]; ot[0] = zacc; ot[1] = zacc;
#pragma unroll
        for (int t = 0; t < 6; ++t) if (t < ntile) {
#pragma unroll
            for (int s = 0; s < 2; ++s) {
                u32x4 pw; pw.x = cvt_pk_bf16(st[t][8 * s], st[t][8 * s + 1]); pw.y = cvt_pk_bf16(st[t][8 * s + 2], st[t][8 * s + 3]); pw.z = cvt_pk_bf16(st[t][8 * s + 4], st[t][8 * s + 5]); pw.w = cvt_pk_bf16(st[t][8 * s + 6], st[t][8 * s + 7]);
                const bf16x8 pb = __builtin_bit_cast(bf16x8, pw);
#pragma unroll
                for (int d0 = 0; d0 < 2; ++d0) {
                    const LAS unsigned char* vp = lds + AB_V0 + (32 * d0 + q) * VT_STRIDE + (32 * t + 16 * s + 4 * hi) * 2;
                    const s16x4 lo = *(const LAS s16x4*)vp, h4 = *(const LAS s16x4*)(vp + 16);
                    const bf16x8 vf = (bf16x8){lo[0], lo[1], lo[2], lo[3], h4[0], h4[1], h4[2], h4[3]};
                    ot[d0] = __builtin_amdgcn_mfma_f32_32x32x16_bf16(vf, pb, ot[d0], 0, 0, 0);
                }
            }
        }
#pragma unroll
        for (int d0 = 0; d0 < 2; ++d0)
#pragma unroll
            for (int rq = 0; rq < 4; ++rq) {
                u32x2 w; w.x = cvt_pk_bf16(ot[d0][4 * rq] * rl, ot[d0][4 * rq + 1] * rl); w.y = cvt_pk_bf16(ot[d0][4 * rq + 2] * rl, ot[d0][4 * rq + 3] * rl);
                *(LAS u32x2*)(ost + q * OST_STRIDE + (32 * d0 + 8 * rq + 4 * hi) * 2) = w;
            }
        LDS_WAIT();
#pragma unroll
        for (int i = 0; i < 4; ++i) {
            const u32x4 o4 = *(const LAS u32x4*)(ost + (rr8 + 8 * i) * OST_STRIDE + c8 * 16), g4 = sg[i];
            const f32x4 p0 = (f32x4){bf_lo(o4.x) * bf_lo(g4.x), bf_hi(o4.x) * bf_hi(g4.x), bf_lo(o4.y) * bf_lo(g4.y), bf_hi(o4.y) * bf_hi(g4.y)} * A8_SCALE;
            const f32x4 p1 = (f32x4){bf_lo(o4.z) * bf_lo(g4.z), bf_hi(o4.z) * bf_hi(g4.z), bf_lo(o4.w) * bf_lo(g4.w), bf_hi(o4.w) * bf_hi(g4.w)} * A8_SCALE;
            *(GAS u32x2*)((GAS unsigned char*)F.A1 + orow8 + (size_t)(8 * i) * PK_A12) = pack8_fp8(p0, p1);
        }
        LDS_WAIT();
    }
#undef AT_ISSUE
    __syncthreads();
}

template <int I> __device__ __forceinline__ void conv_row(f32x2 (&y)[32], const f32x2 (&w)[CW], const unsigned (&pk)[32 + HIST]) {
    if constexpr (I < 32 + HIST) {
        const f32x2 u = (f32x2){bf_lo(pk[I]), bf_hi(pk[I])};
        constexpr int lo = I - (CW - 1) > 0 ? I - (CW - 1) : 0, hi = I < 31 ? I : 31;
#pragma unroll
        for (int o = lo; o <= hi; ++o) y[o] = __builtin_elementwise_fma(w[I - o], u, y[o]);
        conv_row<I + 1>(y, w, pk);
    }
}
__device__ __forceinline__ void conv_phase(Frame& F, int first, int stride) {
    const int tid = F.tid, lane = F.lane, wave = F.wave;
    LAS float* red = (LAS float*)(F.lds + 65536);
    LAS float* stats = red + 8 * 64;
    f32x2 wv[CW];
#pragma unroll
    for (int w = 0; w < CW; ++w) wv[w] = *(const GAS f32x2*)(F.w_dw + w * CD + 2 * tid);
    const f32x2 bdw = *(const GAS f32x2*)(F.b_dw + 2 * tid), lg = *(const GAS f32x2*)(F.ln_g + 2 * tid), lb = *(const GAS f32x2*)(F.ln_b + 2 * tid);
    constexpr int NU_P = MP / 32, NU = NU_P + NB_S, NR = 32 + HIST;
    for (int unit = first; unit < NU; unit += stride) {
        const bool samp = unit >= NU_P;
        const int b = samp ? unit - NU_P : unit >> 7, t0 = samp ? 0 : (unit & 127) * 32;
        const size_t rowbase = samp ? (size_t)MP + b * SEQ_S : (size_t)b * SEQ;
        unsigned pk[NR];
        if (t0 != 0) {
            const GAS bf16_t* rp = (const GAS bf16_t*)F.U + (rowbase + t0 - HIST) * CD + 2 * tid;
#pragma unroll
            for (int i = 0; i < NR; ++i) { pk[i] = *(const GAS unsigned*)rp; rp += CD; asm volatile("" : "+v"(rp)); }
        } else {
            const GAS bf16_t* hp = (const GAS bf16_t*)(samp ? F.UH + (size_t)b * HIST * CD : F.ZROW) + 2 * tid; const int hstride = samp ? CD : 0;
#pragma unroll
            for (int i = 0; i < HIST; ++i) { pk[i] = *(const GAS unsigned*)hp; hp += hstride; asm volatile("" : "+v"(hp)); }
            const GAS bf16_t* rp = (const GAS bf16_t*)F.U + rowbase * CD + 2 * tid;
#pragma unroll
            for (int i = HIST; i < NR; ++i) { pk[i] = *(const GAS unsigned*)rp; rp += CD; asm volatile("" : "+v"(rp)); }
        }
        f32x2 yv[32];
#pragma unroll
        for (int o = 0; o < 32; ++o) yv[o] = bdw;
        conv_row<0>(yv, wv, pk);
        unsigned gb[32];
        const GAS bf16_t* gp = (const GAS bf16_t*)F.SGB + (rowbase + t0) * CD + 2 * tid;
#pragma unroll
        for (int o = 0; o < 32; ++o) { gb[o] = *(const GAS unsigned*)gp; gp += CD; asm volatile("" : "+v"(gp)); }
        float a5[32], a4[16], a3[8], a2[4], a1[2], a0;
        { const bool up = (lane & 32) != 0;
#pragma unroll
          for (int j = 0; j < 32; ++j) { const float s1 = yv[j][0] + yv[j][1], s2 = yv[j][0] * yv[j][0] + yv[j][1] * yv[j][1]; const float keep = up ? s2 : s1, send = up ? s1 : s2; a5[j] = keep + __shfl_xor(send, 32); } }
        { const bool up = (lane & 16) != 0;
#pragma unroll
          for (int j = 0; j < 16; ++j) { const float keep = up ? a5[16 + j] : a5[j], send = up ? a5[j] : a5[16 + j]; a4[j] = keep + __shfl_xor(send, 16); } }
        { const bool up = (lane & 8) != 0;
#pragma unroll
          for (int j = 0; j < 8; ++j) { const float keep = up ? a4[8 + j] : a4[j], send = up ? a4[j] : a4[8 + j]; a3[j] = keep + __shfl_xor(send, 8); } }
        { const bool up = (lane & 4) != 0;
#pragma unroll
          for (int j = 0; j < 4; ++j) { const float keep = up ? a3[4 + j] : a3[j], send = up ? a3[j] : a3[4 + j]; a2[j] = keep + __shfl_xor(send, 4); } }
        { const bool up = (lane & 2) != 0;
#pragma unroll
          for (int j = 0; j < 2; ++j) { const float keep = up ? a2[2 + j] : a2[j], send = up ? a2[j] : a2[2 + j]; a1[j] = keep + __shfl_xor(send, 2); } }
        { const bool up = (lane & 1) != 0; const float keep = up ? a1[1] : a1[0], send = up ? a1[0] : a1[1]; a0 = keep + __shfl_xor(send, 1); }
        red[wave * 64 + lane] = a0;
        __syncthreads();
        if (tid < 32) {
            float S1 = 0.f, S2 = 0.f;
#pragma unroll
            for (int wv = 0; wv < NWAVES; ++wv) { S1 += red[wv * 64 + tid]; S2 += red[wv * 64 + 32 + tid]; }
            const float mean = S1 * (1.0f / CD), var = fmaxf(S2 * (1.0f / CD) - mean * mean, 0.f);
            *(LAS f32x2*)(stats + 2 * tid) = (f32x2){mean, 1.0f / sqrtf(var + LN_EPS)};
        }
        __syncthreads();
        GAS unsigned char* op = (GAS unsigned char*)F.A2 + (rowbase + t0) * PK_A12 + 2 * tid;
#pragma unroll
        for (int o = 0; o < 32; ++o) {
            const f32x2 st = *(const LAS f32x2*)(stats + 2 * o);
            const float n0 = (yv[o][0] - st[0]) * st[1] * lg[0] + lb[0], n1 = (yv[o][1] - st[0]) * st[1] * lg[1] + lb[1];
            *(GAS unsigned short*)op = (unsigned short)cvt2_fp8(n0 * fast_sigmoid(n0) * bf_lo(gb[o]) * A8_SCALE, n1 * fast_sigmoid(n1) * bf_hi(gb[o]) * A8_SCALE, 0, false); op += PK_A12; asm volatile("" : "+v"(op));
        }
    }
    __syncthreads();
}

__device__ __forceinline__ void side_outputs(Frame& F) {
    const int gt = F.vcu * (NWAVES * 64) + F.tid, NGT = F.G * NWAVES * 64;
    constexpr int G_KP = NB_P * WIN * NKV / 8, G_KS = NB_S * SEQ_S * NKV / 8, G_CP = NB_P * HIST * CD / 8, G_CS = NB_S * HIST * CD / 8;
    for (int e = gt; e < 2 * G_KP + 2 * G_KS + G_CP + G_CS; e += NGT) {
        int r = e; const bf16_t* src; float* dst;
        if (r < 2 * G_KP) { const int which = r / G_KP; r %= G_KP; const int b = r / (WIN * NKV / 8), rem = r % (WIN * NKV / 8), i = rem / (NKV / 8), c8 = rem % (NKV / 8);
            src = (which ? F.Vb : F.Kb) + ((size_t)b * SEQ + SEQ - WIN + i) * NKV + c8 * 8; dst = F.out + (which ? OV_P : OK_P) + ((size_t)b * WIN + i) * NKV + c8 * 8; }
        else if (r < 2 * G_KP + 2 * G_KS) { r -= 2 * G_KP; const int which = r / G_KS; r %= G_KS; const int b = r / (SEQ_S * NKV / 8), rem = r % (SEQ_S * NKV / 8), t = rem / (NKV / 8), c8 = rem % (NKV / 8);
            src = (which ? F.Vb : F.Kb) + ((size_t)MP + b * SEQ_S + t) * NKV + c8 * 8; dst = F.out + (which ? OV_S : OK_S) + ((size_t)b * WIN + (WIN - SEQ_S) + t) * NKV + c8 * 8; }
        else if (r < 2 * G_KP + 2 * G_KS + G_CP) { r -= 2 * G_KP + 2 * G_KS; const int b = r / (HIST * CD / 8), rem = r % (HIST * CD / 8), i = rem / (CD / 8), c8 = rem % (CD / 8);
            src = F.UX + ((size_t)b * 32 + (32 - HIST) + i) * CD + c8 * 8; dst = F.out + OC_P + ((size_t)b * HIST + i) * CD + c8 * 8; }
        else { r -= 2 * G_KP + 2 * G_KS + G_CP; const int b = r / (HIST * CD / 8), rem = r % (HIST * CD / 8), i = rem / (CD / 8), c8 = rem % (CD / 8);
            src = F.U + ((size_t)MP + b * SEQ_S + (SEQ_S - HIST) + i) * CD + c8 * 8; dst = F.out + OC_S + ((size_t)b * HIST + i) * CD + c8 * 8; }
        const u32x4 v = *(const GAS u32x4*)src;
        *(GAS f32x4*)dst = (f32x4){bf_lo(v.x), bf_hi(v.x), bf_lo(v.y), bf_hi(v.y)}; *(GAS f32x4*)(dst + 4) = (f32x4){bf_lo(v.z), bf_hi(v.z), bf_lo(v.w), bf_hi(v.w)};
    }
}

__device__ __forceinline__ void p6_final(Frame& F, const bf16_t* ybr) {
    const int gw = F.vcu * NWAVES + F.wave, NGW = F.G * NWAVES, lane = F.lane;
    f32x4 fg[4][2];
#pragma unroll
    for (int j = 0; j < 4; ++j) { fg[j][0] = *(const GAS f32x4*)(F.final_g + 8 * lane + 512 * j); fg[j][1] = *(const GAS f32x4*)(F.final_g + 8 * lane + 512 * j + 4); }
    u32x4 b[2][4]; f32x4 x[2][8];
#define P6_ISSUE(r_, buf_) do { const int rc_ = (r_) < M ? (r_) : M - 1; const GAS u32x4* br_ = (const GAS u32x4*)(ybr + (size_t)rc_ * DM) + lane; \
        const GAS f32x4* xr_ = (const GAS f32x4*)(rc_ < MP ? F.xp + (size_t)rc_ * DM : F.xs + (size_t)(rc_ - MP) * DM) + 2 * lane; \
        _Pragma("unroll") for (int j_ = 0; j_ < 4; ++j_) { b[buf_][j_] = br_[64 * j_]; x[buf_][2 * j_] = xr_[128 * j_]; x[buf_][2 * j_ + 1] = xr_[128 * j_ + 1]; } } while (0)
#define P6_ROW(r_, buf_) do { float ss_ = 0.f; \
        _Pragma("unroll") for (int j_ = 0; j_ < 4; ++j_) { const u32x4 w_ = b[buf_][j_]; \
            x[buf_][2 * j_] += (f32x4){bf_lo(w_.x), bf_hi(w_.x), bf_lo(w_.y), bf_hi(w_.y)}; x[buf_][2 * j_ + 1] += (f32x4){bf_lo(w_.z), bf_hi(w_.z), bf_lo(w_.w), bf_hi(w_.w)}; \
            const f32x4 a_ = x[buf_][2 * j_], c_ = x[buf_][2 * j_ + 1]; \
            ss_ += ((a_[0] * a_[0] + a_[1] * a_[1]) + (a_[2] * a_[2] + a_[3] * a_[3])) + ((c_[0] * c_[0] + c_[1] * c_[1]) + (c_[2] * c_[2] + c_[3] * c_[3])); } \
        const float rstd_ = 1.0f / sqrtf(wave_sum(ss_) * (1.0f / DM) + RMS_EPS); \
        GAS f32x4* o_ = (GAS f32x4*)(F.out + (size_t)(r_) * DM) + 2 * lane; \
        _Pragma("unroll") for (int j_ = 0; j_ < 4; ++j_) { o_[128 * j_] = x[buf_][2 * j_] * rstd_ * fg[j_][0]; o_[128 * j_ + 1] = x[buf_][2 * j_ + 1] * rstd_ * fg[j_][1]; } } while (0)
    int row = gw;
    if (row < M) P6_ISSUE(row, 0);
    for (; row < M; row += 2 * NGW) {
        P6_ISSUE(row + NGW, 1);
        P6_ROW(row, 0);
        if (row + NGW < M) { P6_ISSUE(row + 2 * NGW, 0); P6_ROW(row + NGW, 1); }
    }
#undef P6_ISSUE
#undef P6_ROW
}

constexpr int N_PHASES = 7;
constexpr int WGM1 = 2, WGM2 = 2, WGM3 = 2;
constexpr int REP[7] = {1, 1, 1, 1, 1, 1, 1};
#ifndef MK_N_LAUNCHES
#define MK_N_LAUNCHES 1
#endif
struct Args { const float* in[20]; float* out; unsigned char* ws; int ph_lo, ph_hi; };
__global__ void __launch_bounds__(NWAVES * 64, 2) skel_fwd(Args args) {
    extern __shared__ __attribute__((aligned(16))) unsigned char lds_raw[];
    Frame F;
    F.lds = (LAS unsigned char*)lds_raw;
    F.tid = threadIdx.x; F.lane = F.tid & 63; F.wave = __builtin_amdgcn_readfirstlane(F.tid >> 6);
    F.G = gridDim.x; { const int bx = blockIdx.x; F.vcu = (F.G % 8 == 0) ? (bx % 8) * (F.G / 8) + bx / 8 : bx; }
    unsigned char* ws = args.ws;
    F.xp = args.in[0]; F.xs = args.in[1]; F.cp = args.in[2]; F.cs = args.in[3]; F.cache_k = args.in[4]; F.cache_v = args.in[5]; F.state_conv = args.in[6];
    F.norm_g = args.in[7]; F.w_ada = args.in[8]; F.b_ada = args.in[9]; F.w_in = args.in[10]; F.sinks = args.in[11]; F.w_dw = args.in[12]; F.b_dw = args.in[13];
    F.ln_g = args.in[14]; F.ln_b = args.in[15]; F.w_pa = args.in[16]; F.w_pb = args.in[17]; F.w_out = args.in[18]; F.final_g = args.in[19];
    F.out = args.out;
    F.gate = (float*)(ws + WS_GATE); F.ropec = (float*)(ws + WS_ROPE_C); F.ropes = (float*)(ws + WS_ROPE_S); F.rss = (float*)(ws + WS_RSS); F.part = (float*)(ws + WS_PART);
    F.Win_t = (bf16_t*)(ws + WS_WIN); F.Wa_t = (bf16_t*)(ws + WS_WA); F.Wb_t = (bf16_t*)(ws + WS_WB); F.Wo_t = (bf16_t*)(ws + WS_WO);
    F.W8 = ws + WS_W8; F.H8 = ws + WS_H8;
    F.H = (bf16_t*)(ws + WS_H); F.Qb = (bf16_t*)(ws + WS_Q); F.Kb = (bf16_t*)(ws + WS_K); F.Vb = (bf16_t*)(ws + WS_V);
    F.SGA = (bf16_t*)(ws + WS_SGA); F.U = (bf16_t*)(ws + WS_U); F.SGB = (bf16_t*)(ws + WS_SGB); F.SMG = (bf16_t*)(ws + WS_SMG); F.A1 = (bf16_t*)(ws + WS_A1); F.A2 = (bf16_t*)(ws + WS_A2); F.UH = (bf16_t*)(ws + WS_UH); F.UX = (bf16_t*)(ws + WS_UX); F.HG = (bf16_t*)(ws + WS_HG); F.ZROW = (bf16_t*)(ws + WS_ZROW);
    for (int u = F.tid; u < (LDS_BYTES - LDSCTL_OFF) / 4; u += NWAVES * 64) ((LAS unsigned*)(F.lds + LDSCTL_OFF))[u] = 0u;
    __syncthreads();
    unsigned* ctl = (unsigned*)(ws + WS_CTL);
    XcdBarrier bar; bar.bar = ctl + CW_BAR; bar.x = 0; bar.st = nullptr;
    const int lo = args.ph_lo, hi = args.ph_hi;
    if (hi - lo > 1) bar = xcd_barrier_post(ctl + CW_BAR, (volatile LAS unsigned*)(F.lds + MISC_OFF) + 8);
#define IN(k) (lo <= (k) && (k) < hi)
#define SEAM(k) do { if (IN(k) && IN((k) + 1)) xcd_barrier(bar); } while (0)

    if (IN(0)) { for (int rep = 0; rep < REP[0]; ++rep) p0_prologue(F); SEAM(0); }
    if (IN(1)) { for (int rep = 0; rep < REP[1]; ++rep) { p1_hrows(F); p1_weights(F); } SEAM(1); }
    if (IN(2)) {
        constexpr int NU_B = 64;
        const int nb = F.G >= 2 * NU_B ? NU_B : 0;
        { pg8::Gemm g{F.H, F.HG, F.Win_t, F.Win_t, DM}; pg8::Order S; S.init_inproj(3, F.G, (int)blockIdx.x, F.vcu, WGM1, 0);
          Epi1<false> E{F.Qb, F.Kb, F.Vb, F.SGA, F.U, F.SGB, F.SMG, F.ropec, F.ropes, F.UX};
          for (int rep = 0; rep < REP[2]; ++rep) pg8::gemm_phase<Epi1<false>, true, true, false>(F.lds + RING_OFF, g, S, E); }
        { pg8::Gemm g{F.H8, F.H8, F.W8, F.W8, DM, PK_H8, PK_W8}; pg8::Order S; S.init_inproj(4, F.G, (int)blockIdx.x, F.vcu, WGM1, nb);
          Epi1<true> E{F.Qb, F.Kb, F.Vb, F.SGA, F.U, F.SGB, F.SMG, F.ropec, F.ropes, F.UX};
          for (int rep = 0; rep < REP[2]; ++rep) pg8::gemm_phase<Epi1<true>, true, true, true>(F.lds + RING_OFF, g, S, E); }
        p2_fill(F, (int)blockIdx.x, F.G);
        SEAM(2);
    }
    if (IN(3)) {
        constexpr int NATT = NB_P * 64 * 4 + NB_S * 4;
        for (int rep = 0; rep < REP[3]; ++rep) {
        attn_prompt_loop(F);
        for (int it = F.vcu; it < NATT; it += F.G) if (it >= NB_P * 64 * 4) attn_unit(F, it);
        conv_phase(F, F.G - 1 - F.vcu, F.G);
        side_outputs(F);
        }
        SEAM(3);
    }
    if (IN(4)) {
        bf16_t* MG = F.H;
        pg8::Gemm g{F.A1, F.A2, F.Wa_t, F.Wb_t, NQ, PK_A12, PK_WAB}; pg8::Order S; S.init(M, DM, F.G, (int)blockIdx.x, 1, F.vcu, 1, WGM2);
        Epi2 E{MG, F.SMG};
        for (int rep = 0; rep < REP[4]; ++rep) pg8::gemm_phase<Epi2, true, true, true>(F.lds + RING_OFF, g, S, E);
        SEAM(4);
    }
    if (IN(5)) {
        pg8::Gemm g{F.H, F.H, F.Wo_t, F.Wo_t, DM, PK_MG, PK_WO}; pg8::Order S; S.init(M, DM, F.G, (int)blockIdx.x, 0, F.vcu, 1, WGM3);
        Epi3 E{F.gate, (bf16_t*)(ws + WS_YPRE)};
        for (int rep = 0; rep < REP[5]; ++rep) pg8::gemm_phase<Epi3, true, true, true>(F.lds + RING_OFF, g, S, E);
        SEAM(5);
    }
    if (IN(6)) p6_final(F, (const bf16_t*)(ws + WS_YPRE));
#undef IN
#undef SEAM
}

extern "C" void kernel_launch(void* const* d_in, const int* in_sizes, int n_in, void* d_out, int out_size, void* d_ws, size_t ws_size, hipStream_t stream) {
    static int grid = 0;
    if (grid == 0) {
        if (n_in != 20 || (size_t)out_size != OUT_TOTAL || ws_size < WS_END) { fprintf(stderr, "kernel_launch: unexpected shapes (n_in %d, out %d, ws %zu); nothing launched\n", n_in, out_size, ws_size); grid = -1; return; }
        int dev = 0, cus = 0;
        if (hipGetDevice(&dev) != hipSuccess || hipDeviceGetAttribute(&cus, hipDeviceAttributeMultiprocessorCount, dev) != hipSuccess) { grid = -1; return; }
        if (hipFuncSetAttribute((const void*)skel_fwd, hipFuncAttributeMaxDynamicSharedMemorySize, LDS_BYTES) != hipSuccess) { fprintf(stderr, "kernel_launch: hipFuncSetAttribute failed\n"); grid = -1; return; }
        int per_cu = 0;
        if (hipOccupancyMaxActiveBlocksPerMultiprocessor(&per_cu, (const void*)skel_fwd, NWAVES * 64, LDS_BYTES) != hipSuccess || per_cu < 1) fprintf(stderr, "kernel_launch: occupancy query reports %d\n", per_cu);
        (void)hipGetLastError();
        grid = cus;
    }
    if (grid < 0) return;
    if (hipMemsetAsync((char*)d_ws + WS_CTL, 0, CTL_ZERO_BYTES, stream) != hipSuccess) return;
    Args a{};
    for (int i = 0; i < 20; ++i) a.in[i] = (const float*)d_in[i];
    a.out = (float*)d_out; a.ws = (unsigned char*)d_ws;
#if MK_N_LAUNCHES == 1
    a.ph_lo = 0; a.ph_hi = N_PHASES;
    hipLaunchKernelGGL(skel_fwd, dim3(grid), dim3(NWAVES * 64), LDS_BYTES, stream, a);
#else
    for (int p = 0; p < N_PHASES; ++p) { a.ph_lo = p; a.ph_hi = p + 1; hipLaunchKernelGGL(skel_fwd, dim3(grid), dim3(NWAVES * 64), LDS_BYTES, stream, a); }
#endif
}
```

Measured before the change: 1.319 ms.

## Split grid barriers, move weight transposes earlier, compress merge gates to u8

Grid-wide barriers become separate arrive and wait steps, so independent work runs while other blocks catch up: weight packing, part of the output-weight transpose fill and side outputs now sit between arrive and wait. The merge-gate sigmoids are stored as 8-bit unorm bytes instead of two bf16 arrays, which halves that intermediate's traffic, and the second GEMM's epilogue reconstructs the gate ratio from them. The adaLN prologue is double-buffered, the workspace control memset is shrunk, and the in-projection group size changes. The u8 gate quantization loses some precision, and the split barriers raise the risk of ordering races.

```diff
diff --git a/kernel.hip b/kernel.hip
--- a/kernel.hip
+++ b/kernel.hip
@@ -36,7 +36,7 @@
 constexpr size_t OUT_TOTAL = OC_S + (size_t)NB_S * HIST * CD;
 
 constexpr size_t MiB = 1u << 20;
-constexpr size_t WS_CTL = 0, CTL_ZERO_BYTES = 1 * MiB;
+constexpr size_t WS_CTL = 0, CTL_ZERO_BYTES = 32 * 1024;
 constexpr size_t WS_GATE = 1 * MiB;
 constexpr size_t WS_ROPE_C = 1 * MiB + 512 * 1024, WS_ROPE_S = 2 * MiB;
 constexpr size_t WS_RSS = 8 * MiB;
@@ -74,6 +74,12 @@
 #define LDS_WAIT() asm volatile("s_waitcnt lgkmcnt(0)" ::: "memory")
 #define VM_WAIT() asm volatile("s_waitcnt vmcnt(0)" ::: "memory")
 __device__ __forceinline__ unsigned cvt_pk_bf16(float lo, float hi) { unsigned r; asm volatile("v_cvt_pk_bf16_f32 %0, %1, %2" : "=v"(r) : "v"(lo), "v"(hi)); return r; }
+__device__ __forceinline__ unsigned pack4_u8(f32x4 v, unsigned lo) {
+    unsigned q0 = (unsigned)(v[0] * 255.0f + 0.5f), q1 = (unsigned)(v[1] * 255.0f + 0.5f), q2 = (unsigned)(v[2] * 255.0f + 0.5f), q3 = (unsigned)(v[3] * 255.0f + 0.5f);
+    q0 = q0 > lo ? q0 : lo; q1 = q1 > lo ? q1 : lo; q2 = q2 > lo ? q2 : lo; q3 = q3 > lo ? q3 : lo;
+    return q0 | (q1 << 8) | (q2 << 16) | (q3 << 24);
+}
+__device__ __forceinline__ f32x4 unpack4_u8(unsigned w) { return (f32x4){(float)(w & 0xffu), (float)((w >> 8) & 0xffu), (float)((w >> 16) & 0xffu), (float)(w >> 24)}; }
 __device__ __forceinline__ float bf_lo(unsigned u) { return __uint_as_float(u << 16); }
 __device__ __forceinline__ float bf_hi(unsigned u) { return __uint_as_float(u & 0xffff0000u); }
 __device__ __forceinline__ float fast_sigmoid(float x) { return __builtin_amdgcn_rcpf(1.0f + __builtin_amdgcn_exp2f(-LOG2E * x)); }
@@ -259,11 +265,12 @@
     static constexpr bool PERM = true;
     bf16_t *Qb, *Kb, *Vb, *SGA, *U, *SGB, *SMG; const float* ropec; const float* ropes; bf16_t* UX;
     static constexpr float asc = F8 ? 1.0f / W8_SCALE : 1.0f;
-    static __device__ __forceinline__ int nvm(const pg8::Unit& u) { return (u.pn >= 10 && u.pn < 18) ? 6 : 14; }
+    static __device__ __forceinline__ int nvm(const pg8::Unit& u) { return ((u.pn >= 10 && u.pn < 18) || u.pn >= 22) ? 6 : 14; }
     __device__ __forceinline__ bool operator()(f32x4 (&acc)[2][2][4][2], const pg8::Unit& u, int wr, int wc, int fr, int fq) const {
         const int pn = u.pn, pm = u.pm;
         int rt = wr * 64 + fr;
         asm volatile("" : "+v"(rt));
+        asm volatile("" : "+v"(fq));
         if (F8 ? pn < 5 : pn == 4) {
             const bool isq = pn < 4;
             const int head = isq ? (4 * pn + wc) : wc;
@@ -300,20 +307,20 @@
                 st += ((g & 3) == 3 ? 80 : 16) * CD; asm volatile("" : "+v"(st));
             }
         } else if (F8 && pn >= 22) {
-            GAS bf16_t* st = (GAS bf16_t*)SMG + ((size_t)pm * 256 + rt) * DM + (pn - 22) * 128 + wc * 32 + 8 * fq;
+            unsigned lo_ = (unsigned)rt * 4096u + (unsigned)(wc * 64 + fq * 16); asm volatile("" : "+v"(lo_));
+            GAS unsigned char* st = (GAS unsigned char*)SMG + ((size_t)pm * 256 * 4096 + (size_t)(pn - 22) * 256) + lo_;
             const float nl2 = -LOG2E * asc;
 #pragma unroll
             for (int g = 0; g < 8; ++g) {
                 const int ai = g >> 2, m = g & 3;
-                f32x4 r0, r1, b0, b1; const f32x4 a0 = acc[ai][0][m][0], a1 = acc[ai][0][m][1], g0 = acc[ai][1][m][0], g1 = acc[ai][1][m][1];
+                f32x4 sa0, sa1, sb0, sb1; const f32x4 a0 = acc[ai][0][m][0], a1 = acc[ai][0][m][1], g0 = acc[ai][1][m][0], g1 = acc[ai][1][m][1];
 #pragma unroll
                 for (int i = 0; i < 4; ++i) {
-                    const float ea0 = 1.0f + __builtin_amdgcn_exp2f(fminf(nl2 * a0[i], 40.f)), eb0 = 1.0f + __builtin_amdgcn_exp2f(fminf(nl2 * g0[i], 40.f));
-                    const float ea1 = 1.0f + __builtin_amdgcn_exp2f(fminf(nl2 * a1[i], 40.f)), eb1 = 1.0f + __builtin_amdgcn_exp2f(fminf(nl2 * g1[i], 40.f));
-                    b0[i] = __builtin_amdgcn_rcpf(eb0); r0[i] = eb0 * __builtin_amdgcn_rcpf(ea0); b1[i] = __builtin_amdgcn_rcpf(eb1); r1[i] = eb1 * __builtin_amdgcn_rcpf(ea1);
+                    sa0[i] = __builtin_amdgcn_rcpf(1.0f + __builtin_amdgcn_exp2f(nl2 * a0[i])); sa1[i] = __builtin_amdgcn_rcpf(1.0f + __builtin_amdgcn_exp2f(nl2 * a1[i]));
+                    sb0[i] = __builtin_amdgcn_rcpf(1.0f + __builtin_amdgcn_exp2f(nl2 * g0[i])); sb1[i] = __builtin_amdgcn_rcpf(1.0f + __builtin_amdgcn_exp2f(nl2 * g1[i]));
                 }
-                *(GAS u32x4*)st = pack8(r0, r1); *(GAS u32x4*)(st + (size_t)M * DM) = pack8(b0, b1);
-                st += ((g & 3) == 3 ? 80 : 16) * DM; asm volatile("" : "+v"(st));
+                *(GAS u32x4*)st = (u32x4){pack4_u8(sa0, 0u), pack4_u8(sa1, 0u), pack4_u8(sb0, 1u), pack4_u8(sb1, 1u)};
+                st += ((g & 3) == 3 ? 80 : 16) * 4096; asm volatile("" : "+v"(st));
             }
         } else {
             bf16_t* d0; int ldc, ct, mode;
@@ -342,31 +349,41 @@
 };
 struct Epi2 {
     static constexpr bool PERM = true;
-    static __device__ __forceinline__ int nvm(const pg8::Unit& u) { return (u.sel != 0 && u.qm == 15) ? 30 : 14; }
+    static __device__ __forceinline__ int nvm(const pg8::Unit& u) { return 14; }
+    __device__ __forceinline__ void touch(const pg8::Unit&, int, int, LAS unsigned char*) const {}
     bf16_t* MG; const bf16_t* SMG;
     __device__ __forceinline__ bool operator()(f32x4 (&acc)[2][2][4][2], const pg8::Unit& u, int wr, int wc, int fr, int fq) const {
         const int rt = wr * 64 + fr; const int c0 = u.pn * 256 + wc * 32 + 8 * fq;
         const bool fin = u.sel != 0;
-        const GAS bf16_t* ls = (const GAS bf16_t*)SMG + (fin ? (size_t)M * DM : 0) + ((size_t)u.pm * 256 + rt) * DM + c0;
-        GAS unsigned char* st = (GAS unsigned char*)MG + ((size_t)u.pm * 256 + rt) * PK_MG + c0;
+        const GAS unsigned char* ls = (const GAS unsigned char*)SMG + ((size_t)u.pm * 256 + rt) * 4096 + u.pn * 512 + wc * 128 + fq * 32;
+        GAS unsigned char* st = (GAS unsigned char*)MG + ((size_t)u.pm * 256 + rt) * PK_MG + u.pn * 256 + wc * 64 + fq * 16;
         constexpr int DEPTH = 4;
         u32x4 sg[DEPTH][2];
-#define EPI2_LOAD(g, buf) do { sg[buf][0] = *(const GAS u32x4*)ls; sg[buf][1] = *(const GAS u32x4*)(ls + 128); ls += (((g) & 3) == 3 ? 80 : 16) * DM; asm volatile("" : "+v"(ls)); } while (0)
+#define EPI2_LOAD(g, buf) do { sg[buf][0] = *(const GAS u32x4*)ls; sg[buf][1] = *(const GAS u32x4*)(ls + 16); ls += (((g) & 3) == 3 ? 80 : 16) * 4096; asm volatile("" : "+v"(ls)); } while (0)
 #pragma unroll
         for (int g = 0; g < DEPTH - 1; ++g) EPI2_LOAD(g, g);
 #pragma unroll
         for (int g = 0; g < 8; ++g) {
             if (g + DEPTH - 1 < 8) EPI2_LOAD(g + DEPTH - 1, (g + DEPTH - 1) % DEPTH);
             const int ai = g >> 2, m = g & 3;
+            u32x2 o2[2];
 #pragma unroll
             for (int bj = 0; bj < 2; ++bj) {
                 const u32x4 s4 = sg[g % DEPTH][bj];
                 f32x4 v0 = acc[ai][bj][m][0], v1 = acc[ai][bj][m][1];
-                v0[0] *= bf_lo(s4.x); v0[1] *= bf_hi(s4.x); v0[2] *= bf_lo(s4.y); v0[3] *= bf_hi(s4.y);
-                v1[0] *= bf_lo(s4.z); v1[1] *= bf_hi(s4.z); v1[2] *= bf_lo(s4.w); v1[3] *= bf_hi(s4.w);
-                if (fin) { if (u.qm & (1 << (2 * ai + bj))) *(GAS u32x2*)(st + bj * 128) = pack8_fp8(v0 * (MG8_SCALE / (A8_SCALE * W8_SCALE)), v1 * (MG8_SCALE / (A8_SCALE * W8_SCALE))); }
-                else { acc[ai][bj][m][0] = v0; acc[ai][bj][m][1] = v1; }
-            }
+                const f32x4 b0 = unpack4_u8(s4.z), b1 = unpack4_u8(s4.w);
+                if (fin) {
+                    constexpr float fs = MG8_SCALE / (A8_SCALE * W8_SCALE * 255.0f);
+                    o2[bj] = pack8_fp8(v0 * b0 * fs, v1 * b1 * fs);
+                } else {
+                    const f32x4 a0 = unpack4_u8(s4.x), a1 = unpack4_u8(s4.y);
+#pragma unroll
+                    for (int i = 0; i < 4; ++i) { v0[i] *= a0[i] * __builtin_amdgcn_rcpf(b0[i]); v1[i] *= a1[i] * __builtin_amdgcn_rcpf(b1[i]); }
+                    acc[ai][bj][m][0] = v0; acc[ai][bj][m][1] = v1;
+                }
+            }
+            if (fin) { const int q2 = (u.qm >> (2 * ai)) & 3;
+                if (q2 == 3) *(GAS u32x4*)st = (u32x4){o2[0].x, o2[0].y, o2[1].x, o2[1].y}; else if (q2 == 1) *(GAS u32x2*)st = o2[0]; else if (q2 == 2) *(GAS u32x2*)(st + 8) = o2[1]; }
             st += ((g & 3) == 3 ? 80 : 16) * PK_MG; asm volatile("" : "+v"(st));
         }
 #undef EPI2_LOAD
@@ -462,6 +479,48 @@
     __syncthreads();
 }
 
+__device__ __forceinline__ void xcd_barrier_arrive(const XcdBarrier& b) {
+    asm volatile("s_waitcnt vmcnt(0)" ::: "memory");
+    __syncthreads();
+    if (threadIdx.x == 0) {
+        unsigned* bar = b.bar;
+        __builtin_amdgcn_s_waitcnt(0);
+        unsigned nloc = b.st[0], nx = b.st[1];
+        if (nloc == 0u) { xcd_barrier_complete(bar, b.x, nloc, nx); b.st[0] = nloc; b.st[1] = nx; }
+        const unsigned old = xb_add(&bar[XB_XSUB(b.x)], 1u);
+        const unsigned gen = old / nloc;
+        unsigned tg = 0u, last = 0u, toplast = 0u;
+        if (old + 1u == (gen + 1u) * nloc) {
+            last = 1u;
+            __builtin_amdgcn_fence(__ATOMIC_RELEASE, "agent");
+            asm volatile("s_waitcnt vmcnt(0)" ::: "memory");
+            const unsigned og = xb_add(&bar[XB_TOP], 1u);
+            tg = og / nx;
+            if (og + 1u == (tg + 1u) * nx) { toplast = 1u; xb_add(&bar[XB_TOPGEN], 1u); }
+        }
+        b.st[2] = gen; b.st[3] = tg; b.st[4] = last; b.st[5] = toplast;
+    }
+}
+__device__ __forceinline__ void xcd_barrier_wait(const XcdBarrier& b) {
+    asm volatile("s_waitcnt vmcnt(0)" ::: "memory");
+    __syncthreads();
+    if (threadIdx.x == 0) {
+        unsigned* bar = b.bar;
+        const unsigned gen = b.st[2], tg = b.st[3], last = b.st[4], toplast = b.st[5];
+        if (last) {
+            if (!toplast) XB_SPIN(xb_ld(&bar[XB_TOPGEN]) == tg, bar);
+            __builtin_amdgcn_fence(__ATOMIC_ACQUIRE, "agent");
+            xb_add(&bar[XB_XGEN(b.x)], 1u);
+            asm volatile("s_waitcnt vmcnt(0)" ::: "memory");
+        } else {
+            XB_SPIN(xb_ld(&bar[XB_XGEN(b.x)]) == gen, bar);
+            __builtin_amdgcn_fence(__ATOMIC_ACQUIRE, "agent");
+            asm volatile("s_waitcnt vmcnt(0)" ::: "memory");
+        }
+    }
+    __syncthreads();
+}
+
 struct Frame {
     LAS unsigned char* lds;
     int tid, lane, wave, vcu, G;
@@ -488,8 +547,8 @@
     return n;
 }
 struct TrBlk { f32x4 a, b, c, d, e, f, g, h; };
-__device__ __forceinline__ void tr_load(const float* W, int N, int k0, int n0s, int lane, TrBlk& v) {
-    const GAS float* p = (const GAS float*)W + (size_t)(k0 + (lane >> 3)) * N + n0s + 4 * (lane & 7);
+__device__ __forceinline__ void tr_load(const float* W, int N, int k0, int n0s, int lane, TrBlk& v, bool permn = false) {
+    const GAS float* p = (const GAS float*)W + (size_t)(k0 + (lane >> 3)) * N + n0s + (permn ? 16 * ((lane & 7) >> 1) + 4 * (lane & 1) : 4 * (lane & 7));
     v.a = *(const GAS f32x4*)p; v.b = *(const GAS f32x4*)(p + (size_t)8 * N); v.c = *(const GAS f32x4*)(p + (size_t)16 * N); v.d = *(const GAS f32x4*)(p + (size_t)24 * N);
     v.e = *(const GAS f32x4*)(p + (size_t)32 * N); v.f = *(const GAS f32x4*)(p + (size_t)40 * N); v.g = *(const GAS f32x4*)(p + (size_t)48 * N); v.h = *(const GAS f32x4*)(p + (size_t)56 * N);
 }
@@ -532,7 +591,7 @@
             for (int r = 0; r < 16; ++r) { acc0[r] = 0.f; acc1[r] = 0.f; }
             constexpr int NHF = DM / KS_ADA / 64;
             static_assert(NHF % 2 == 0, "adaLN k chunks come in pairs");
-            float wb[NHF][32], cv[NMOD];
+            float wb[2][32], cv[NMOD];
             const GAS float* wp = (const GAS float*)F.w_ada + (size_t)(ks * (DM / KS_ADA) + 8 * kh) * MOD_N + n;
             const GAS float* cpp_ = (const GAS float*)F.cp + ks * (DM / KS_ADA) + lane; const GAS float* csp_ = (const GAS float*)F.cs + ks * (DM / KS_ADA) + lane;
 #define ADA_LOADW(buf_) do { _Pragma("unroll") for (int kp_ = 0; kp_ < 32; ++kp_) { wb[buf_][kp_] = *wp; wp += ((kp_ & 7) == 7 ? 9 : 1) * MOD_N; asm volatile("" : "+v"(wp)); } } while (0)
@@ -544,11 +603,12 @@
                     acc0 = __builtin_amdgcn_mfma_f32_32x32x16_bf16(__builtin_bit_cast(bf16x8, a0_), __builtin_bit_cast(bf16x8, b_), acc0, 0, 0, 0); \
                     acc1 = __builtin_amdgcn_mfma_f32_32x32x16_bf16(__builtin_bit_cast(bf16x8, a1_), __builtin_bit_cast(bf16x8, b_), acc1, 0, 0, 0); } \
                 LDS_WAIT(); asm volatile("" ::: "memory"); } while (0)
-            ADA_LOADC();
-#pragma unroll
-            for (int hf = 0; hf < NHF; ++hf) ADA_LOADW(hf);
-#pragma unroll
-            for (int hf = 0; hf < NHF; ++hf) { ADA_STAGE(); if (hf + 1 < NHF) ADA_LOADC(); ADA_MMA(hf); }
+            ADA_LOADW(0); ADA_LOADC();
+#pragma unroll 1
+            for (int hf = 0; hf < NHF; hf += 2) {
+                ADA_STAGE(); ADA_LOADW(1); ADA_LOADC(); ADA_MMA(0);
+                ADA_STAGE(); if (hf + 2 < NHF) { ADA_LOADW(0); ADA_LOADC(); } ADA_MMA(1);
+            }
 #undef ADA_LOADW
 #undef ADA_LOADC
 #undef ADA_STAGE
@@ -563,7 +623,7 @@
 }
 
 
-__device__ __forceinline__ void p2_fill(Frame& F, int idx, int nfill) {
+__device__ __forceinline__ void p2_fill(Frame& F, int idx, int nfill, int part) {
     LAS float* scr = (LAS float*)(F.lds + RING_OFF + F.wave * 16384);
     const int gw = idx * NWAVES + F.wave, NGW = nfill * NWAVES, lane = F.lane, tid = F.tid;
     constexpr int I_PA = (NQ / 64) * (DM / 32), I_PB = (CD / 64) * (DM / 32), I_WO = (DM / 64) * (DM / 32);
@@ -572,13 +632,15 @@
         const float* wpa_ = F.w_pa; const float* wpb_ = F.w_pb; const float* wo_ = F.w_out; asm volatile("" : "+s"(wpa_), "+s"(wpb_), "+s"(wo_));
 #define P2F_SRC(it) ((it) < I_PA ? wpa_ : ((it) < I_PA + I_PB ? wpb_ : wo_))
 #define P2F_REL(it) ((it) < I_PA ? (it) : ((it) < I_PA + I_PB ? (it) - I_PA : (it) - I_PA - I_PB))
-        int it = gw; bool have = it < I_PA + I_PB + I_WO;
-        if (have) { const int r = P2F_REL(it); tr_load(P2F_SRC(it), DM, 64 * (r / (DM / 32)), 32 * (r % (DM / 32)), lane, v); }
+#define P2F_N0S(it, nb) ((it) < I_PA + I_PB ? ((nb) >> 3) * 256 + 64 * ((nb) & 3) + 8 * (((nb) & 7) >> 2) : 32 * (nb))
+        const int it1 = part == 0 ? I_PA + I_PB : I_PA + I_PB + I_WO;
+        int it = (part == 0 ? 0 : I_PA + I_PB) + gw; bool have = it < it1;
+        if (have) { const int r = P2F_REL(it); tr_load(P2F_SRC(it), DM, 64 * (r / (DM / 32)), P2F_N0S(it, r % (DM / 32)), lane, v, (it) < I_PA + I_PB); }
         while (have) {
             const int cur = it; it += NGW;
             tr_scatter(v, scr, lane);
-            const bool nxt = it < I_PA + I_PB + I_WO;
-            if (nxt) { const int r = P2F_REL(it); tr_load(P2F_SRC(it), DM, 64 * (r / (DM / 32)), 32 * (r % (DM / 32)), lane, v); }
+            const bool nxt = it < it1;
+            if (nxt) { const int r = P2F_REL(it); tr_load(P2F_SRC(it), DM, 64 * (r / (DM / 32)), P2F_N0S(it, r % (DM / 32)), lane, v, (it) < I_PA + I_PB); }
             const int r = P2F_REL(cur), kb = r / (DM / 32), nb = r % (DM / 32);
             if (cur < I_PA) transpose_item8(PK_WAB, (unsigned char*)F.Wa_t, 64 * kb, 32 * nb, W8_SCALE, scr, lane);
             else if (cur < I_PA + I_PB) transpose_item8(PK_WAB, (unsigned char*)F.Wb_t, 64 * kb, 32 * nb, W8_SCALE, scr, lane);
@@ -586,6 +648,7 @@
             have = nxt;
         }
     }
+    if (part == 0) return;
     for (int bi = idx; bi < NMOD; bi += nfill) {
         const int k = 4 * tid;
         f32x4 a = *(const GAS f32x4*)(F.b_ada + 2 * DM + k);
@@ -600,8 +663,6 @@
         float* dst = F.out + (which ? OV_S : OK_S) + (size_t)b * WIN * NKV + (size_t)q * 4;
         *(GAS f32x4*)dst = *(const GAS f32x4*)src;
     }
-    for (int e = gt; e < NB_S * HIST * CD / 4; e += NGT) { const f32x4 v = *(const GAS f32x4*)(F.state_conv + (size_t)e * 4); u32x2 w; w.x = cvt_pk_bf16(v[0], v[1]); w.y = cvt_pk_bf16(v[2], v[3]); *(GAS u32x2*)(F.UH + (size_t)e * 4) = w; }
-    if (gt < CD / 2) *(GAS unsigned*)(F.ZROW + 2 * gt) = 0u;
 }
 
 __device__ __forceinline__ void p1_weights(Frame& F) {
@@ -631,6 +692,8 @@
         const float fr = (float)(rev - __builtin_floor(rev));
         *(GAS float*)(F.ropec + e) = __builtin_amdgcn_cosf(fr); *(GAS float*)(F.ropes + e) = __builtin_amdgcn_sinf(fr);
     }
+    for (int e = gt; e < NB_S * HIST * CD / 4; e += NGT) { const f32x4 v = *(const GAS f32x4*)(F.state_conv + (size_t)e * 4); u32x2 w; w.x = cvt_pk_bf16(v[0], v[1]); w.y = cvt_pk_bf16(v[2], v[3]); *(GAS u32x2*)(F.UH + (size_t)e * 4) = w; }
+    if (gt < CD / 2) *(GAS unsigned*)(F.ZROW + 2 * gt) = 0u;
 }
 
 __device__ __forceinline__ void p1_hrows(Frame& F) {
@@ -1015,7 +1078,7 @@
 }
 
 constexpr int N_PHASES = 7;
-constexpr int WGM1 = 2, WGM2 = 2, WGM3 = 2;
+constexpr int WGM1 = 4, WGM2 = 2, WGM3 = 2;
 constexpr int REP[7] = {1, 1, 1, 1, 1, 1, 1};
 #ifndef MK_N_LAUNCHES
 #define MK_N_LAUNCHES 1
@@ -1046,8 +1109,10 @@
 #define IN(k) (lo <= (k) && (k) < hi)
 #define SEAM(k) do { if (IN(k) && IN((k) + 1)) xcd_barrier(bar); } while (0)
 
-    if (IN(0)) { for (int rep = 0; rep < REP[0]; ++rep) p0_prologue(F); SEAM(0); }
-    if (IN(1)) { for (int rep = 0; rep < REP[1]; ++rep) { p1_hrows(F); p1_weights(F); } SEAM(1); }
+#define ARRIVE(k) do { if (IN(k) && IN((k) + 1)) xcd_barrier_arrive(bar); } while (0)
+#define WAIT(k) do { if (IN(k) && IN((k) + 1)) xcd_barrier_wait(bar); } while (0)
+    if (IN(0)) { p0_prologue(F); ARRIVE(0); p1_weights(F); WAIT(0); }
+    if (IN(1)) { p1_hrows(F); ARRIVE(1); p2_fill(F, (int)blockIdx.x, F.G, 0); WAIT(1); }
     if (IN(2)) {
         constexpr int NU_B = 64;
         const int nb = F.G >= 2 * NU_B ? NU_B : 0;
@@ -1057,8 +1122,9 @@
         { pg8::Gemm g{F.H8, F.H8, F.W8, F.W8, DM, PK_H8, PK_W8}; pg8::Order S; S.init_inproj(4, F.G, (int)blockIdx.x, F.vcu, WGM1, nb);
           Epi1<true> E{F.Qb, F.Kb, F.Vb, F.SGA, F.U, F.SGB, F.SMG, F.ropec, F.ropes, F.UX};
           for (int rep = 0; rep < REP[2]; ++rep) pg8::gemm_phase<Epi1<true>, true, true, true>(F.lds + RING_OFF, g, S, E); }
-        p2_fill(F, (int)blockIdx.x, F.G);
-        SEAM(2);
+        ARRIVE(2);
+        p2_fill(F, (int)blockIdx.x, F.G, 1);
+        WAIT(2);
     }
     if (IN(3)) {
         constexpr int NATT = NB_P * 64 * 4 + NB_S * 4;
@@ -1066,9 +1132,10 @@
         attn_prompt_loop(F);
         for (int it = F.vcu; it < NATT; it += F.G) if (it >= NB_P * 64 * 4) attn_unit(F, it);
         conv_phase(F, F.G - 1 - F.vcu, F.G);
+        ARRIVE(3);
         side_outputs(F);
-        }
-        SEAM(3);
+        WAIT(3);
+        }
     }
     if (IN(4)) {
         bf16_t* MG = F.H;
@@ -1086,6 +1153,8 @@
     if (IN(6)) p6_final(F, (const bf16_t*)(ws + WS_YPRE));
 #undef IN
 #undef SEAM
+#undef ARRIVE
+#undef WAIT
 }
 
 extern "C" void kernel_launch(void* const* d_in, const int* in_sizes, int n_in, void* d_out, int out_size, void* d_ws, size_t ws_size, hipStream_t stream) {
```

Measured after the change: 1.268 ms. -3.9%, faster.
